# Kernel tuning notes

Hardware: AMD Instinct MI355X
Metric: run time of the kernel (lower is better)

## Reference

```python
"""Hybrid decoder block: Hymba-style meta tokens, Conformer macaron SwiGLU FFNs, and a
Griffin-style gated parallel merge of two token mixers (Conformer convolution module and
S5 diagonal complex state-space layer).

Inputs:  x (BATCH, SEQ, D_MODEL) float32 plus learned parameters (per-layer tensors carry
         a leading DEPTH axis; meta tokens and final norm are shared).
Output:  (BATCH, SEQ, D_MODEL); the 16 meta-token positions are dropped.
All mixing is causal: the depthwise convolution is left-padded and the SSM is a forward scan.
"""
import math
import jax, jax.numpy as jnp
from jax import lax

D_MODEL = 1024
BATCH = 4
SEQ = 4096
DEPTH = 1

N_META = 16
D_FF = 2816
D_CONV = 512
CONV_WIDTH = 31
D_SSM = 512
SSM_GROUP = 16
N_SSM_GROUPS = D_SSM // SSM_GROUP
SSM_STATE = 64
N_BRANCHES = 2
D_IN = 2 * D_CONV + D_SSM + N_BRANCHES * D_MODEL
DT_MIN = 1e-3
DT_MAX = 1e-1
EPS = 1e-6


def rms_norm(x, g):
    xf = x.astype(jnp.float32)
    y = xf * lax.rsqrt(jnp.mean(xf * xf, axis=-1, keepdims=True) + EPS)
    return (y * g.astype(jnp.float32)).astype(x.dtype)


def swiglu_ffn(x, w1, w3, w2):
    return (jax.nn.silu(x @ w1) * (x @ w3)) @ w2


def conformer_conv_branch(a, dw, dw_b, ln_g, ln_b, w_proj):
    """a: (B, L, 2*D_CONV) pointwise-projected input -> (B, L, D_MODEL)."""
    v, g = jnp.split(a, 2, axis=-1)
    z = v * jax.nn.sigmoid(g)
    z = lax.conv_general_dilated(
        z, dw[:, None, :].astype(z.dtype), window_strides=(1,),
        padding=((CONV_WIDTH - 1, 0),),
        dimension_numbers=("NWC", "WIO", "NWC"),
        feature_group_count=D_CONV) + dw_b
    zf = z.astype(jnp.float32)
    mu = jnp.mean(zf, axis=-1, keepdims=True)
    var = jnp.mean(jnp.square(zf - mu), axis=-1, keepdims=True)
    zf = (zf - mu) * lax.rsqrt(var + EPS) * ln_g.astype(jnp.float32) + ln_b.astype(jnp.float32)
    z = jax.nn.silu(zf).astype(a.dtype)
    return z @ w_proj


def s5_branch(u, lam_re, lam_im, log_dt, b_re, b_im, c_re, c_im, d_skip, w_v, w_g):
    """u: (B, L, D_SSM) -> (B, L, D_MODEL). Grouped MIMO complex-diagonal SSM, ZOH, then GLU."""
    bsz, seq_len, _ = u.shape
    uf = u.astype(jnp.float32).reshape(bsz, seq_len, N_SSM_GROUPS, SSM_GROUP)
    lam = lax.complex(lam_re.astype(jnp.float32), lam_im.astype(jnp.float32))
    dt = jnp.exp(log_dt.astype(jnp.float32))[:, None]
    lam_bar = jnp.exp(lam * dt)
    b = lax.complex(b_re.astype(jnp.float32), b_im.astype(jnp.float32))
    b_bar = ((lam_bar - 1.0) / lam)[..., None] * b
    bu = jnp.einsum("blgh,gph->blgp", uf.astype(jnp.complex64), b_bar)
    a = jnp.broadcast_to(lam_bar, bu.shape)

    def combine(e1, e2):
        a1, s1 = e1
        a2, s2 = e2
        return a1 * a2, a2 * s1 + s2

    _, states = lax.associative_scan(combine, (a, bu), axis=1)
    c = lax.complex(c_re.astype(jnp.float32), c_im.astype(jnp.float32))
    y = jnp.einsum("blgp,ghp->blgh", states, c).real \
        + d_skip.astype(jnp.float32).reshape(N_SSM_GROUPS, SSM_GROUP) * uf
    y = jax.nn.gelu(y.reshape(bsz, seq_len, D_SSM)).astype(u.dtype)
    return (y @ w_v) * jax.nn.sigmoid(y @ w_g)


def setup_inputs(seed: int = 0) -> dict:
    key = jax.random.key(seed)
    ks = jax.random.split(key, 32)
    f32 = jnp.float32
    nrm = lambda k, shape, scale: jax.random.normal(k, shape, f32) * scale
    gain = lambda k, shape: 1.0 + 0.02 * jax.random.normal(k, shape, f32)
    G, P, H = N_SSM_GROUPS, SSM_STATE, SSM_GROUP
    n_idx = jnp.arange(P, dtype=f32)
    return {
        "x": nrm(ks[0], (BATCH, SEQ, D_MODEL), 1.0),
        "meta_tokens": nrm(ks[1], (N_META, D_MODEL), 1.0),
        "ffn1_norm": gain(ks[2], (DEPTH, D_MODEL)),
        "ffn1_w1": nrm(ks[3], (DEPTH, D_MODEL, D_FF), D_MODEL ** -0.5),
        "ffn1_w3": nrm(ks[4], (DEPTH, D_MODEL, D_FF), D_MODEL ** -0.5),
        "ffn1_w2": nrm(ks[5], (DEPTH, D_FF, D_MODEL), D_FF ** -0.5),
        "mix_norm": gain(ks[6], (DEPTH, D_MODEL)),
        "w_in": nrm(ks[7], (DEPTH, D_MODEL, D_IN), D_MODEL ** -0.5),
        "b_gate": nrm(ks[8], (DEPTH, N_BRANCHES * D_MODEL), 0.01),
        "conv_dw": nrm(ks[9], (DEPTH, CONV_WIDTH, D_CONV), CONV_WIDTH ** -0.5),
        "conv_dw_b": nrm(ks[10], (DEPTH, D_CONV), 0.01),
        "conv_ln_g": gain(ks[11], (DEPTH, D_CONV)),
        "conv_ln_b": nrm(ks[12], (DEPTH, D_CONV), 0.01),
        "conv_proj": nrm(ks[13], (DEPTH, D_CONV, D_MODEL), D_CONV ** -0.5),
        "ssm_lam_re": -0.5 + 0.01 * jax.random.normal(ks[14], (DEPTH, G, P), f32),
        "ssm_lam_im": math.pi * n_idx + 0.01 * jax.random.normal(ks[15], (DEPTH, G, P), f32),
        "ssm_log_dt": jax.random.uniform(ks[16], (DEPTH, G), f32,
                                         minval=math.log(DT_MIN), maxval=math.log(DT_MAX)),
        "ssm_b_re": nrm(ks[17], (DEPTH, G, P, H), (2.0 * H) ** -0.5),
        "ssm_b_im": nrm(ks[18], (DEPTH, G, P, H), (2.0 * H) ** -0.5),
        "ssm_c_re": nrm(ks[19], (DEPTH, G, H, P), (2.0 * P) ** -0.5),
        "ssm_c_im": nrm(ks[20], (DEPTH, G, H, P), (2.0 * P) ** -0.5),
        "ssm_d": nrm(ks[21], (DEPTH, D_SSM), 1.0),
        "ssm_w_v": nrm(ks[22], (DEPTH, D_SSM, D_MODEL), D_SSM ** -0.5),
        "ssm_w_g": nrm(ks[23], (DEPTH, D_SSM, D_MODEL), D_SSM ** -0.5),
        "w_out": nrm(ks[24], (DEPTH, D_MODEL, D_MODEL), D_MODEL ** -0.5),
        "ffn2_norm": gain(ks[25], (DEPTH, D_MODEL)),
        "ffn2_w1": nrm(ks[26], (DEPTH, D_MODEL, D_FF), D_MODEL ** -0.5),
        "ffn2_w3": nrm(ks[27], (DEPTH, D_MODEL, D_FF), D_MODEL ** -0.5),
        "ffn2_w2": nrm(ks[28], (DEPTH, D_FF, D_MODEL), D_FF ** -0.5),
        "final_norm": gain(ks[29], (D_MODEL,)),
    }


def reference(x, meta_tokens, ffn1_norm, ffn1_w1, ffn1_w3, ffn1_w2, mix_norm, w_in, b_gate,
              conv_dw, conv_dw_b, conv_ln_g, conv_ln_b, conv_proj,
              ssm_lam_re, ssm_lam_im, ssm_log_dt, ssm_b_re, ssm_b_im, ssm_c_re, ssm_c_im,
              ssm_d, ssm_w_v, ssm_w_g, w_out, ffn2_norm, ffn2_w1, ffn2_w3, ffn2_w2, final_norm):
    bsz = x.shape[0]
    meta = jnp.broadcast_to(meta_tokens[None].astype(x.dtype), (bsz, N_META, D_MODEL))
    h = jnp.concatenate([meta, x], axis=1)
    for l in range(DEPTH):
        h = h + 0.5 * swiglu_ffn(rms_norm(h, ffn1_norm[l]), ffn1_w1[l], ffn1_w3[l], ffn1_w2[l])
        u = rms_norm(h, mix_norm[l])
        proj = u @ w_in[l]
        conv_in, ssm_in, gate_in = jnp.split(proj, [2 * D_CONV, 2 * D_CONV + D_SSM], axis=-1)
        y_conv = conformer_conv_branch(conv_in, conv_dw[l], conv_dw_b[l], conv_ln_g[l],
                                       conv_ln_b[l], conv_proj[l])
        y_ssm = s5_branch(ssm_in, ssm_lam_re[l], ssm_lam_im[l], ssm_log_dt[l], ssm_b_re[l],
                          ssm_b_im[l], ssm_c_re[l], ssm_c_im[l], ssm_d[l], ssm_w_v[l], ssm_w_g[l])
        g_conv, g_ssm = jnp.split(jax.nn.sigmoid(gate_in + b_gate[l]), 2, axis=-1)
        h = h + (g_conv * y_conv + g_ssm * y_ssm) @ w_out[l]
        h = h + 0.5 * swiglu_ffn(rms_norm(h, ffn2_norm[l]), ffn2_w1[l], ffn2_w3[l], ffn2_w2[l])
    h = rms_norm(h, final_norm)
    return h[:, N_META:]
```

## Files before the change

kernel.hip:

```cpp
#include <hip/hip_runtime.h>
#include <cstdio>
#include <cstdint>

#ifndef MK_N_LAUNCHES
#define MK_N_LAUNCHES 1
#endif
#ifndef DUPK
#define DUPK -1
#endif

__device__ __forceinline__ int lane_id_opaque() { int l; asm volatile("v_mbcnt_lo_u32_b32 %0, -1, 0\n\tv_mbcnt_hi_u32_b32 %0, -1, %0" : "=v"(l)); return l; }
namespace pg8 {
#define PG8_LAS __attribute__((address_space(3)))
typedef unsigned short bf16_t;
typedef short bf16x8 __attribute__((ext_vector_type(8)));
typedef float f32x4 __attribute__((ext_vector_type(4)));
typedef unsigned u32x4 __attribute__((ext_vector_type(4)));
constexpr int BM = 256, BK = 64, HALF = 128, HTB = HALF * BK * 2, STAGE_BYTES = 8 * HTB, NXCD = 8, WGM = 8;

__host__ __device__ __forceinline__ int lds_byte(int r, int c) { const int st = (r >> 4) * 2 + (c >> 5), rr = r & 15, cc = c & 31, ob = rr * 64 + cc * 2; return st * 1024 + (ob ^ (((ob >> 9) & 1) << 5)); }
__host__ __device__ __forceinline__ void stage_rc(int b, int& R, int& C) { const int st = b / 1024, sb = b % 1024, swz = sb ^ (((sb >> 9) & 1) << 5); R = (st >> 1) * 16 + swz / 64; C = (st & 1) * 32 + (swz % 64) / 2; }
__host__ __device__ __forceinline__ int perm32(int rho) { const int n = rho >> 4, i = rho & 15; return 8 * (i >> 2) + 4 * n + (i & 3); }

struct Unit { int pm, pn, kind; const char* A; const char* B; };
struct Gemm { int lda, ldb, K; };

__device__ __forceinline__ bool static_tile(int i, int G, int c, int nM, int nN, int& pm, int& pn) {
    const int nwg = nM * nN; const long L = (long)i * G + c; if (L >= nwg) return false;
    int wgid = (int)L; { const int q = nwg / NXCD, r = nwg % NXCD, xcd = wgid % NXCD, off = wgid / NXCD; wgid = (xcd < r ? xcd * (q + 1) : r * (q + 1) + (xcd - r) * q) + off; }
    const int nig = WGM * nN, gid = wgid / nig, fm = gid * WGM, gsz = (nM - fm) < WGM ? (nM - fm) : WGM;
    pm = fm + ((wgid % nig) % gsz); pn = (wgid % nig) / gsz; return true;
}
struct GridOrder {
    int nM, nN, G, c; const char* A; const char* B; size_t tA, tB;
    __device__ __forceinline__ bool next(int i, Unit& u) const { int pm, pn; if (!static_tile(i, G, c, nM, nN, pm, pn)) return false; u.pm = pm; u.pn = pn; u.kind = 0; u.A = A + (size_t)pm * tA; u.B = B + (size_t)pn * tB; return true; }
    __device__ __forceinline__ void a_ready(const Unit&) const {}
    __device__ __forceinline__ void done(const Unit&) const {}
};

__device__ __forceinline__ unsigned cvt_pk_bf16(float lo, float hi) { unsigned r; asm volatile("v_cvt_pk_bf16_f32 %0, %1, %2" : "=v"(r) : "v"(lo), "v"(hi)); return r; }

template <class Epi, class Sched>
__device__ __forceinline__ void gemm_phase(PG8_LAS unsigned char* lds, const int wid  , const Gemm g, const Sched& S, const Epi& E) {
    const int lane = lane_id_opaque(), tid = wid * 64 + lane, wr = wid >> 2, wc = wid & 3, fr = lane & 15, fq = lane >> 4;
    const int K = g.K, nt = K / BK;
    unsigned voffA[2], voffB[2];
#pragma unroll
    for (int i = 0; i < 2; ++i) { int R, C; stage_rc(tid * 16 + i * 8192, R, C); const int Rb = (R & ~31) + perm32(R & 31);
        voffA[i] = (unsigned)(R * g.lda + C) * 2u; voffB[i] = (unsigned)(Rb * g.ldb + C) * 2u; }
    const size_t kstep = (size_t)(BK * 2);
    const size_t hstepA = (size_t)HALF * g.lda * 2, hstepB = (size_t)HALF * g.ldb * 2;
    const unsigned ldsw = (unsigned)wid * 1024u;
    const int aoff = lds_byte(wr * 64 + fr, fq * 8), boff = lds_byte(wc * 32 + fr, fq * 8);
#define PG8_SA(b, h) (((b) * 2 + (h)) * HTB)
#define PG8_SB(b, h) ((4 + (b) * 2 + (h)) * HTB)
#define PG8_STAGE(bufoff, gbase, voff) do { _Pragma("unroll") for (int _i = 0; _i < 2; ++_i) \
        __builtin_amdgcn_global_load_lds((const unsigned*)((const char*)(gbase) + (voff)[_i]), (PG8_LAS unsigned*)(lds + (bufoff) + ldsw + _i * 8192), 16, 0, 0); } while (0)
#define PG8_LDA(dst, b, h) do { _Pragma("unroll") for (int m = 0; m < 4; ++m) _Pragma("unroll") for (int k = 0; k < 2; ++k) dst[m][k] = *(const PG8_LAS bf16x8*)(lds + PG8_SA(b, h) + aoff + m * 2048 + k * 1024); } while (0)
#define PG8_LDB(dst, b, h) do { _Pragma("unroll") for (int n = 0; n < 2; ++n) _Pragma("unroll") for (int k = 0; k < 2; ++k) dst[n][k] = *(const PG8_LAS bf16x8*)(lds + PG8_SB(b, h) + boff + n * 2048 + k * 1024); } while (0)
#define PG8_MMA(ai, bj, At, Bt) do { __builtin_amdgcn_s_setprio(1); _Pragma("unroll") for (int m = 0; m < 4; ++m) _Pragma("unroll") for (int n = 0; n < 2; ++n) _Pragma("unroll") for (int k = 0; k < 2; ++k) \
        acc[ai][bj][m][n] = __builtin_amdgcn_mfma_f32_16x16x32_bf16(Bt[n][k], At[m][k], acc[ai][bj][m][n], 0, 0, 0); __builtin_amdgcn_s_setprio(0); } while (0)
#define PG8_WAIT_V(n) asm volatile("s_waitcnt vmcnt(" #n ")" ::: "memory")
#define PG8_WAIT_L(n) asm volatile("s_waitcnt lgkmcnt(" #n ")" ::: "memory")
#define PG8_BAR __builtin_amdgcn_s_barrier()
#define PG8_SCHED __builtin_amdgcn_sched_barrier(0)
    Unit cur, nxt; int ui = 0;
    if (!S.next(0, cur)) return;
    f32x4 acc[2][2][4][2];
#pragma unroll
    for (int a = 0; a < 2; ++a)
#pragma unroll
        for (int b = 0; b < 2; ++b)
#pragma unroll
            for (int m = 0; m < 4; ++m)
#pragma unroll
                for (int n = 0; n < 2; ++n) acc[a][b][m][n] = (f32x4){0.f, 0.f, 0.f, 0.f};
    bf16x8 At[4][2], B0[2][2], B1[2][2];
    const char* cA = cur.A; const char* cB = cur.B;
    S.a_ready(cur);
    PG8_STAGE(PG8_SB(0, 0), cB, voffB); PG8_STAGE(PG8_SB(0, 1), cB + hstepB, voffB); PG8_STAGE(PG8_SA(0, 0), cA, voffA); PG8_STAGE(PG8_SA(0, 1), cA + hstepA, voffA);
    if (wr == 1) PG8_BAR;
    PG8_WAIT_V(2); PG8_BAR;
    PG8_STAGE(PG8_SB(1, 0), cB + kstep, voffB); PG8_STAGE(PG8_SA(1, 0), cA + kstep, voffA); PG8_STAGE(PG8_SB(1, 1), cB + hstepB + kstep, voffB);
    PG8_WAIT_V(6); PG8_BAR;
    for (;;) {
        const bool has_next = S.next(ui + 1, nxt);
        const char* nA = has_next ? nxt.A : cA; const char* nB = has_next ? nxt.B : cB;
        for (int t = 0; t < nt; t += 2) {
            const bool last = (t == nt - 2);
            const char* a1 = cA + (size_t)(t + 1) * kstep;
            const char* a2 = last ? nA : cA + (size_t)(t + 2) * kstep; const char* b2 = last ? nB : cB + (size_t)(t + 2) * kstep;
            const char* a3 = a2 + kstep; const char* b3 = b2 + kstep;
            if (last && has_next) S.a_ready(nxt);
            PG8_LDB(B0, 0, 0); PG8_LDB(B1, 0, 1); PG8_SCHED; PG8_LDA(At, 0, 0); PG8_STAGE(PG8_SA(1, 1), a1 + hstepA, voffA);
            PG8_WAIT_V(8); PG8_WAIT_L(0); PG8_BAR; PG8_MMA(0, 0, At, B0); PG8_MMA(0, 1, At, B1); PG8_BAR; PG8_SCHED;
            PG8_LDA(At, 0, 1); PG8_STAGE(PG8_SB(0, 0), b2, voffB); PG8_STAGE(PG8_SB(0, 1), b2 + hstepB, voffB); PG8_STAGE(PG8_SA(0, 0), a2, voffA);
            PG8_WAIT_V(8); PG8_WAIT_L(0); PG8_BAR; PG8_MMA(1, 0, At, B0); PG8_MMA(1, 1, At, B1); PG8_BAR; PG8_SCHED;
            PG8_LDB(B0, 1, 0); PG8_LDB(B1, 1, 1); PG8_SCHED; PG8_LDA(At, 1, 0); PG8_STAGE(PG8_SA(0, 1), a2 + hstepA, voffA);
            PG8_WAIT_V(8); PG8_WAIT_L(0); PG8_BAR; PG8_MMA(0, 0, At, B0); PG8_MMA(0, 1, At, B1); PG8_BAR; PG8_SCHED;
            PG8_LDA(At, 1, 1); PG8_STAGE(PG8_SB(1, 0), b3, voffB); PG8_STAGE(PG8_SB(1, 1), b3 + hstepB, voffB); PG8_STAGE(PG8_SA(1, 0), a3, voffA);
            PG8_WAIT_V(8); PG8_WAIT_L(0); PG8_BAR; PG8_MMA(1, 0, At, B0); PG8_MMA(1, 1, At, B1); PG8_BAR; PG8_SCHED;
        }
        if (wr == 0) PG8_BAR;
        E(acc, cur, wr, wc); S.done(cur);
        if (!has_next) break;
#pragma unroll
        for (int a = 0; a < 2; ++a)
#pragma unroll
            for (int b = 0; b < 2; ++b)
#pragma unroll
                for (int m = 0; m < 4; ++m)
#pragma unroll
                    for (int n = 0; n < 2; ++n) acc[a][b][m][n] = (f32x4){0.f, 0.f, 0.f, 0.f};
        cur = nxt; cA = nA; cB = nB; ++ui;
        if (wr == 1) PG8_BAR;
    }
    PG8_WAIT_V(0);
    PG8_BAR;
#undef PG8_SA
#undef PG8_SB
#undef PG8_STAGE
#undef PG8_LDA
#undef PG8_LDB
#undef PG8_MMA
#undef PG8_WAIT_V
#undef PG8_WAIT_L
#undef PG8_BAR
#undef PG8_SCHED
}
}

constexpr int NWAVES = 8;
constexpr int D = 1024, BATCH = 4, SEQ = 4096, NMETA = 16, DFF = 2816, DCONV = 512, CWID = 31, DSSM = 512, HG = 16, NG = 32, PS = 64;
constexpr int DIN = 2 * DCONV + DSSM + 2 * D;
constexpr int M = BATCH * SEQ;
constexpr int NCH = M / 16;
constexpr int UXK = 384;
constexpr float EPS = 1e-6f;
constexpr int PER_PHASE = 10;
constexpr int N_LAUNCHES = MK_N_LAUNCHES;

constexpr size_t MiB = 1u << 20;
constexpr size_t WS_CTL = 0, CTL_ZERO_BYTES = 1 * MiB;
constexpr size_t WS_BS2 = 1 * MiB;
constexpr size_t WS_WSI = 7 * MiB;
constexpr size_t WS_SMALL = 9 * MiB;
constexpr size_t WS_LAMC = WS_SMALL;
constexpr size_t WS_SMETA = WS_SMALL + 16384;
constexpr size_t WS_SS0 = WS_SMALL + 32768;
constexpr size_t WS_HIDM = WS_SMALL + 32768 + 4 * 65536;
constexpr size_t WS_H1M = WS_HIDM + 16 * DFF * 4;
constexpr size_t WS_SSD = WS_H1M + 16 * D * 4;
constexpr size_t WS_W13A = 11 * MiB, WS_W2A = 22 * MiB, WS_WIN = 28 * MiB, WS_WCAT = 35 * MiB, WS_WOUT = 38 * MiB, WS_W13B = 40 * MiB, WS_W2B = 51 * MiB;
constexpr size_t WS_AB = 57 * MiB;
constexpr size_t WS_H1 = 89 * MiB;
constexpr size_t WS_HID = 153 * MiB;
constexpr size_t WS_Z = WS_HID;
constexpr size_t WS_UX = WS_HID + 17 * MiB;
constexpr size_t WS_ZC = WS_HID + 42 * MiB;
constexpr size_t WS_Y = WS_HID + 58 * MiB;
constexpr size_t WS_MC = WS_HID;
constexpr size_t WS_S = WS_HID + 74 * MiB;
constexpr size_t WS_END = 256 * MiB;
static_assert(WS_SSD + 65536 <= WS_W13A, "small tables");
static_assert(WS_W2B + (size_t)D * DFF * 2 <= WS_AB && WS_AB + (size_t)M * D * 2 <= WS_H1 && WS_H1 + (size_t)M * D * 4 <= WS_HID, "ws map 1");
static_assert(WS_Z + (size_t)(M + 16) * DCONV * 2 <= WS_UX && WS_UX + (size_t)NG * (NCH + 1) * UXK * 2 <= WS_ZC && WS_ZC + (size_t)M * DCONV * 2 <= WS_Y && WS_Y + (size_t)M * DSSM * 2 <= WS_S, "ws map 2");
static_assert(WS_MC + (size_t)M * D * 2 <= WS_ZC, "MC overlay");
static_assert(WS_HID + (size_t)M * DFF * 2 <= WS_END && WS_S + (size_t)NCH * NG * 128 * 4 <= WS_END, "ws end");
static_assert(WS_W13A + (size_t)2 * DFF * D * 2 <= WS_W2A && WS_W2A + (size_t)D * DFF * 2 <= WS_WIN && WS_WIN + (size_t)DIN * D * 2 <= WS_WCAT && WS_WCAT + (size_t)3072 * 512 * 2 <= WS_WOUT && WS_WOUT + (size_t)D * D * 2 <= WS_W13B && WS_W13B + (size_t)2 * DFF * D * 2 <= WS_W2B, "weights");
static_assert(WS_BS2 + (size_t)NG * 256 * UXK * 2 <= WS_WSI && WS_WSI + (size_t)NG * 128 * 256 * 2 <= WS_SMALL, "ssm mats");
constexpr int CW_BAR = 4096;
constexpr int CW_FIN = 16384;

constexpr int RING_OFF = 0, RING_BYTES = 131072;
constexpr int LDSCTL_OFF = RING_BYTES, MISC_OFF = LDSCTL_OFF + 320;
constexpr int LDS_BYTES = 147456;

#define GAS __attribute__((address_space(1)))
#define LAS __attribute__((address_space(3)))
typedef unsigned short bf16;
typedef unsigned v4u __attribute__((ext_vector_type(4)));
typedef unsigned v2u __attribute__((ext_vector_type(2)));
typedef float f32x4 __attribute__((ext_vector_type(4)));
typedef float f32x2 __attribute__((ext_vector_type(2)));
typedef short bf16x8 __attribute__((ext_vector_type(8)));
typedef GAS unsigned gu32;
#define RLX_AGENT __ATOMIC_RELAXED, __HIP_MEMORY_SCOPE_AGENT
#define LDS_WAIT() asm volatile("s_waitcnt lgkmcnt(0)" ::: "memory")
#define VM_WAIT() asm volatile("s_waitcnt vmcnt(0)" ::: "memory")
__device__ __forceinline__ unsigned f2bf(float f) { unsigned u = __builtin_bit_cast(unsigned, f); return (u + 0x7fffu + ((u >> 16) & 1u)) >> 16; }
__device__ __forceinline__ unsigned pk2(float lo, float hi) { return f2bf(lo) | (f2bf(hi) << 16); }
__device__ __forceinline__ float bf2f(unsigned h) { return __builtin_bit_cast(float, h << 16); }
__device__ __forceinline__ float fsigmoid(float x) { return __builtin_amdgcn_rcpf(1.f + __builtin_amdgcn_exp2f(-1.44269504089f * x)); }
__device__ __forceinline__ float fsilu(float x) { return x * fsigmoid(x); }
__device__ __forceinline__ float fgelu_tanh(float x) { return x * fsigmoid(1.5957691216f * (x + 0.044715f * x * x * x)); }
__device__ __forceinline__ float wave_sum(float v) {
#pragma unroll
    for (int o = 1; o < 64; o <<= 1) v += __shfl_xor(v, o);
    return v;
}

#define XB_TMO      128
#define XB_XCNT(j)  (256  + 64 * (j))
#define XB_XSUB(j)  (1280 + 64 * (j))
#define XB_XGEN(j)  (2304 + 64 * (j))
#define XB_TOP      3328
#define XB_TOPGEN   3392
#define XCD_BAR_WORDS 3456
#define XB_SPIN_CAP (1u << 18)
__device__ __forceinline__ unsigned xb_ld(unsigned* p)              { return __hip_atomic_load(p, __ATOMIC_RELAXED, __HIP_MEMORY_SCOPE_AGENT); }
__device__ __forceinline__ unsigned xb_add(unsigned* p, unsigned v) { return __hip_atomic_fetch_add(p, v, __ATOMIC_RELAXED, __HIP_MEMORY_SCOPE_AGENT); }
__device__ __forceinline__ unsigned xb_xcc_id() { return (unsigned)__builtin_amdgcn_s_getreg((3 << 11) | 20) & 0xFu; }
#define XB_SPIN(cond, bar) do { unsigned _sp = 0; while (cond) { __builtin_amdgcn_s_sleep(1); \
    if ((++_sp & 255u) == 0u) { if (xb_ld(&(bar)[XB_TMO])) break; if (_sp > XB_SPIN_CAP) { atomicAdd(&(bar)[XB_TMO], 1u); break; } } } } while (0)
struct XcdBarrier { unsigned* bar; unsigned x; volatile LAS unsigned* st; };
__device__ __forceinline__ XcdBarrier xcd_barrier_post(unsigned* bar, volatile LAS unsigned* st) {
    XcdBarrier b; b.bar = bar; b.x = xb_xcc_id(); b.st = st;
    if (threadIdx.x == 0) (void)xb_add(&bar[XB_XCNT(b.x)], 1u);
    return b;
}
__device__ __forceinline__ void xcd_barrier_complete(unsigned* bar, unsigned x, unsigned& nloc, unsigned& nx) {
    const unsigned G = gridDim.x * gridDim.y * gridDim.z;
    unsigned sum, cnt, mine, sp = 0u;
    for (;;) {
        sum = 0u; cnt = 0u; mine = 0u;
#pragma unroll
        for (unsigned j = 0; j < 16; ++j) { const unsigned c = xb_ld(&bar[XB_XCNT(j)]); sum += c; cnt += (c > 0u) ? 1u : 0u; mine = (j == x) ? c : mine; }
        if (sum == G) break;
        __builtin_amdgcn_s_sleep(1);
        if ((++sp & 255u) == 0u) { if (xb_ld(&bar[XB_TMO])) break; if (sp > XB_SPIN_CAP) { atomicAdd(&bar[XB_TMO], 1u); break; } }
    }
    nloc = mine > 0u ? mine : 1u; nx = cnt > 0u ? cnt : 1u;
}
__device__ __forceinline__ void xcd_barrier(const XcdBarrier& b) {
    asm volatile("s_waitcnt vmcnt(0)" ::: "memory");
    __syncthreads();
    if (threadIdx.x == 0) {
        unsigned* bar = b.bar;
        __builtin_amdgcn_s_waitcnt(0);
        unsigned nloc = b.st[0], nx = b.st[1];
        if (nloc == 0u) { xcd_barrier_complete(bar, b.x, nloc, nx); b.st[0] = nloc; b.st[1] = nx; }
        const unsigned old = xb_add(&bar[XB_XSUB(b.x)], 1u);
        const unsigned gen = old / nloc;
        if (old + 1u == (gen + 1u) * nloc) {
            __builtin_amdgcn_fence(__ATOMIC_RELEASE, "agent");
            asm volatile("s_waitcnt vmcnt(0)" ::: "memory");
            const unsigned og = xb_add(&bar[XB_TOP], 1u);
            const unsigned tg = og / nx;
            if (og + 1u == (tg + 1u) * nx) xb_add(&bar[XB_TOPGEN], 1u);
            else XB_SPIN(xb_ld(&bar[XB_TOPGEN]) == tg, bar);
            __builtin_amdgcn_fence(__ATOMIC_ACQUIRE, "agent");
            xb_add(&bar[XB_XGEN(b.x)], 1u);
            asm volatile("s_waitcnt vmcnt(0)" ::: "memory");
        } else {
            XB_SPIN(xb_ld(&bar[XB_XGEN(b.x)]) == gen, bar);
            __builtin_amdgcn_fence(__ATOMIC_ACQUIRE, "agent");
            asm volatile("s_waitcnt vmcnt(0)" ::: "memory");
        }
    }
    __syncthreads();
}

struct Args { const float* in[30]; float* out; unsigned char* ws; int ph_lo, ph_hi, li, dupk; };
struct Frame {
    LAS unsigned char* lds; volatile LAS unsigned* MISC; gu32* ctl;
    int tid, lane, wave, vcu, G;
    float* out; unsigned char* ws;
};
enum { I_X = 0, I_META, I_F1N, I_F1W1, I_F1W3, I_F1W2, I_MIXN, I_WIN, I_BGATE, I_DW, I_DWB, I_LNG, I_LNB, I_CPROJ, I_LRE, I_LIM, I_LDT, I_BRE, I_BIM, I_CRE, I_CIM, I_SD, I_WV, I_WG, I_WOUT, I_F2N, I_F2W1, I_F2W3, I_F2W2, I_FINN };

using pg8::Unit; using pg8::cvt_pk_bf16;
__device__ __forceinline__ v4u pack8(const f32x4 a, const f32x4 b) { v4u w; w.x = cvt_pk_bf16(a[0], a[1]); w.y = cvt_pk_bf16(a[2], a[3]); w.z = cvt_pk_bf16(b[0], b[1]); w.w = cvt_pk_bf16(b[2], b[3]); return w; }
__device__ __forceinline__ void unpack8(const v4u w, float (&o)[8]) { o[0] = bf2f(w.x & 0xffffu); o[1] = bf2f(w.x >> 16); o[2] = bf2f(w.y & 0xffffu); o[3] = bf2f(w.y >> 16); o[4] = bf2f(w.z & 0xffffu); o[5] = bf2f(w.z >> 16); o[6] = bf2f(w.w & 0xffffu); o[7] = bf2f(w.w >> 16); }
__device__ __forceinline__ float rs_of(const float* SS, int row) { return 1.0f / sqrtf(SS[row] * (1.0f / D) + EPS); }

struct EpiSwiglu {
    bf16* HID; const float* SS;
    __device__ __forceinline__ void operator()(const f32x4 (&acc)[2][2][4][2], const Unit& u, int wr, int wc) const {
        const int lane_ = lane_id_opaque(), fr = lane_ & 15, fq = lane_ >> 4;
        const int row0 = u.pm * 256 + wr * 64 + fr, col0 = u.pn * 128 + wc * 32 + 8 * fq;
#pragma unroll
        for (int ai = 0; ai < 2; ++ai)
#pragma unroll
            for (int m = 0; m < 4; ++m) { const int row = row0 + ai * 128 + m * 16; const float rs = rs_of(SS, row);
                f32x4 o0, o1;
#pragma unroll
                for (int j = 0; j < 4; ++j) { o0[j] = fsilu(acc[ai][0][m][0][j] * rs) * (acc[ai][1][m][0][j] * rs); o1[j] = fsilu(acc[ai][0][m][1][j] * rs) * (acc[ai][1][m][1][j] * rs); }
                *(v4u*)(HID + (size_t)row * DFF + col0) = pack8(o0, o1); }
    }
};
template <bool RBF16> struct EpiResid {
    const void* R; bf16* OB; float* SS; float alpha;
    __device__ __forceinline__ void operator()(const f32x4 (&acc)[2][2][4][2], const Unit& u, int wr, int wc) const {
        const int lane_ = lane_id_opaque(), fr = lane_ & 15, fq = lane_ >> 4;
        const int row0 = u.pm * 256 + wr * 64 + fr, col0 = u.pn * 256 + wc * 32 + 8 * fq;
#pragma unroll
        for (int ai = 0; ai < 2; ++ai)
#pragma unroll
            for (int m = 0; m < 4; ++m) { const int row = row0 + ai * 128 + m * 16; float ss = 0.f;
#pragma unroll
                for (int bj = 0; bj < 2; ++bj) { const size_t off = (size_t)row * D + col0 + bj * 128; f32x4 r0, r1;
                    if (RBF16) { float t[8]; unpack8(*(const v4u*)((const bf16*)R + off), t); r0 = (f32x4){t[0], t[1], t[2], t[3]}; r1 = (f32x4){t[4], t[5], t[6], t[7]}; }
                    else { r0 = *(const f32x4*)((const float*)R + off); r1 = *(const f32x4*)((const float*)R + off + 4); }
                    const f32x4 o0 = r0 + acc[ai][bj][m][0] * alpha, o1 = r1 + acc[ai][bj][m][1] * alpha;
                    *(v4u*)(OB + off) = pack8(o0, o1);
                    ss += (o0[0] * o0[0] + o0[1] * o0[1]) + (o0[2] * o0[2] + o0[3] * o0[3]) + (o1[0] * o1[0] + o1[1] * o1[1]) + (o1[2] * o1[2] + o1[3] * o1[3]); }
                ss += __shfl_xor(ss, 16); ss += __shfl_xor(ss, 32);
                if (fq == 0) atomicAdd(SS + row, ss);
                asm volatile("" ::: "memory"); }
    }
};
struct EpiFinal {
    const bf16* R; float* OUT; float* SS; unsigned* cnt; const float* gain; float alpha;
    __device__ __forceinline__ void operator()(f32x4 (&acc)[2][2][4][2], const Unit& u, int wr, int wc) const {
        const int lane_ = lane_id_opaque(), fr = lane_ & 15, fq = lane_ >> 4;
        const int row0 = u.pm * 256 + wr * 64 + fr, col0 = u.pn * 256 + wc * 32 + 8 * fq;
#pragma unroll
        for (int ai = 0; ai < 2; ++ai)
#pragma unroll
            for (int m = 0; m < 4; ++m) { const int row = row0 + ai * 128 + m * 16; float ss = 0.f;
#pragma unroll
                for (int bj = 0; bj < 2; ++bj) { const size_t off = (size_t)row * D + col0 + bj * 128; float t[8]; unpack8(*(const v4u*)(R + off), t);
                    const f32x4 o0 = (f32x4){t[0], t[1], t[2], t[3]} + acc[ai][bj][m][0] * alpha, o1 = (f32x4){t[4], t[5], t[6], t[7]} + acc[ai][bj][m][1] * alpha;
                    acc[ai][bj][m][0] = o0; acc[ai][bj][m][1] = o1;
                    ss += (o0[0] * o0[0] + o0[1] * o0[1]) + (o0[2] * o0[2] + o0[3] * o0[3]) + (o1[0] * o1[0] + o1[1] * o1[1]) + (o1[2] * o1[2] + o1[3] * o1[3]); }
                ss += __shfl_xor(ss, 16); ss += __shfl_xor(ss, 32);
                if (fq == 0) atomicAdd(SS + row, ss);
                asm volatile("" ::: "memory"); }
        asm volatile("s_waitcnt vmcnt(0)" ::: "memory");
        unsigned* cw = cnt + 64 * u.pm;
        if (lane_ == 0) __hip_atomic_fetch_add(cw, 1u, __ATOMIC_RELAXED, __HIP_MEMORY_SCOPE_AGENT);
        { unsigned sp = 0; while ((unsigned)__builtin_amdgcn_readfirstlane((int)__hip_atomic_load(cw, __ATOMIC_RELAXED, __HIP_MEMORY_SCOPE_AGENT)) < 32u) { __builtin_amdgcn_s_sleep(2); if (++sp > (1u << 20)) break; } }
        f32x4 g[2][2];
#pragma unroll
        for (int bj = 0; bj < 2; ++bj) { g[bj][0] = *(const f32x4*)(gain + col0 + bj * 128); g[bj][1] = *(const f32x4*)(gain + col0 + bj * 128 + 4); }
#pragma unroll
        for (int ai = 0; ai < 2; ++ai)
#pragma unroll
            for (int m = 0; m < 4; ++m) { const int row = row0 + ai * 128 + m * 16;
                float tot = 0.f; if (fq == 0) tot = __hip_atomic_fetch_add(SS + row, 0.0f, __ATOMIC_RELAXED, __HIP_MEMORY_SCOPE_AGENT);
                tot = __shfl(tot, fr);
                const float rs = 1.0f / sqrtf(tot * (1.0f / D) + EPS);
#pragma unroll
                for (int bj = 0; bj < 2; ++bj) { const size_t off = (size_t)row * D + col0 + bj * 128;
                    *(f32x4*)(OUT + off) = acc[ai][bj][m][0] * rs * g[bj][0]; *(f32x4*)(OUT + off + 4) = acc[ai][bj][m][1] * rs * g[bj][1]; }
                asm volatile("" ::: "memory"); }
    }
};
struct EpiMix {
    const float* SS; bf16* Z; bf16* UX; bf16* G; const float* bgate;
    __device__ __forceinline__ void operator()(const f32x4 (&acc)[2][2][4][2], const Unit& u, int wr, int wc) const {
        const int lane_ = lane_id_opaque(), fr = lane_ & 15, fq = lane_ >> 4;
        const int row0 = u.pm * 256 + wr * 64 + fr;
        if (u.pn < 4) {
            const int col0 = u.pn * 128 + wc * 32 + 8 * fq;
#pragma unroll
            for (int ai = 0; ai < 2; ++ai)
#pragma unroll
                for (int m = 0; m < 4; ++m) { const int row = row0 + ai * 128 + m * 16; const float rs = rs_of(SS, row); f32x4 o0, o1;
#pragma unroll
                    for (int j = 0; j < 4; ++j) { o0[j] = (acc[ai][0][m][0][j] * rs) * fsigmoid(acc[ai][1][m][0][j] * rs); o1[j] = (acc[ai][0][m][1][j] * rs) * fsigmoid(acc[ai][1][m][1][j] * rs); }
                    *(v4u*)(Z + (size_t)row * DCONV + col0) = pack8(o0, o1); }
        } else if (u.pn < 6) {
#pragma unroll
            for (int ai = 0; ai < 2; ++ai)
#pragma unroll
                for (int m = 0; m < 4; ++m) { const int row = row0 + ai * 128 + m * 16; const float rs = rs_of(SS, row); const int ci = row >> 4, tt = row & 15;
#pragma unroll
                    for (int bj = 0; bj < 2; ++bj) { const int c = (u.pn - 4) * 256 + bj * 128 + wc * 32 + 8 * fq, g = c >> 4, h0 = c & 15;
                        *(v4u*)(UX + ((size_t)(g * (NCH + 1) + ci) * UXK + tt * 16 + h0)) = pack8(acc[ai][bj][m][0] * rs, acc[ai][bj][m][1] * rs); } }
        } else {
#pragma unroll
            for (int bj = 0; bj < 2; ++bj) { const int c = (u.pn - 6) * 256 + bj * 128 + wc * 32 + 8 * fq;
                const f32x4 b0 = *(const f32x4*)(bgate + c), b1 = *(const f32x4*)(bgate + c + 4);
#pragma unroll
                for (int ai = 0; ai < 2; ++ai)
#pragma unroll
                    for (int m = 0; m < 4; ++m) { const int row = row0 + ai * 128 + m * 16; const float rs = rs_of(SS, row); f32x4 o0, o1;
#pragma unroll
                        for (int j = 0; j < 4; ++j) { o0[j] = fsigmoid(acc[ai][bj][m][0][j] * rs + b0[j]); o1[j] = fsigmoid(acc[ai][bj][m][1][j] * rs + b1[j]); }
                        *(v4u*)(G + (size_t)row * 2048 + c) = pack8(o0, o1); } }
        }
    }
};
struct EpiSsmY {
    const bf16* UX; const float* dskip; bf16* Y;
    __device__ __forceinline__ void operator()(const f32x4 (&acc)[2][2][4][2], const Unit& u, int wr, int wc) const {
        const int lane_ = lane_id_opaque(), fr = lane_ & 15, fq = lane_ >> 4;
        const int b = u.pm, g = u.pn, h0 = 8 * (fq & 1);
        const f32x4 d0 = *(const f32x4*)(dskip + g * 16 + h0), d1 = *(const f32x4*)(dskip + g * 16 + h0 + 4);
#pragma unroll
        for (int ai = 0; ai < 2; ++ai)
#pragma unroll
            for (int m = 0; m < 4; ++m) { const int r = ai * 128 + wr * 64 + m * 16 + fr;
#pragma unroll
                for (int bj = 0; bj < 2; ++bj) { const int tt = 8 * bj + 2 * wc + (fq >> 1);
                    float uu[8]; unpack8(*(const v4u*)(UX + ((size_t)(g * (NCH + 1) + b * 256 + r) * UXK + tt * 16 + h0)), uu);
                    f32x4 o0, o1;
#pragma unroll
                    for (int j = 0; j < 4; ++j) { o0[j] = fgelu_tanh(acc[ai][bj][m][0][j] + d0[j] * uu[j]); o1[j] = fgelu_tanh(acc[ai][bj][m][1][j] + d1[j] * uu[4 + j]); }
                    *(v4u*)(Y + ((size_t)(b * SEQ + r * 16 + tt) * DSSM + g * 16 + h0)) = pack8(o0, o1); }
                asm volatile("" ::: "memory"); }
    }
};
struct EpiMerge {
    const bf16* G; bf16* MC; bf16* MG;
    __device__ __forceinline__ void operator()(const f32x4 (&acc)[2][2][4][2], const Unit& u, int wr, int wc) const {
        const int lane_ = lane_id_opaque(), fr = lane_ & 15, fq = lane_ >> 4;
        const int row0 = u.pm * 256 + wr * 64 + fr;
        if (u.kind == 0) {
#pragma unroll
            for (int ai = 0; ai < 2; ++ai)
#pragma unroll
                for (int m = 0; m < 4; ++m) { const int row = row0 + ai * 128 + m * 16;
#pragma unroll
                    for (int bj = 0; bj < 2; ++bj) { const int c = u.pn * 256 + bj * 128 + wc * 32 + 8 * fq;
                        float gg[8]; unpack8(*(const v4u*)(G + (size_t)row * 2048 + c), gg); f32x4 o0, o1;
#pragma unroll
                        for (int j = 0; j < 4; ++j) { o0[j] = gg[j] * acc[ai][bj][m][0][j]; o1[j] = gg[4 + j] * acc[ai][bj][m][1][j]; }
                        *(v4u*)(MC + (size_t)row * D + c) = pack8(o0, o1); } }
        } else {
            const int c = u.pn * 256 + (u.kind - 1) * 128 + wc * 32 + 8 * fq;
#pragma unroll
            for (int ai = 0; ai < 2; ++ai)
#pragma unroll
                for (int m = 0; m < 4; ++m) { const int row = row0 + ai * 128 + m * 16;
                    float gg[8], mc[8]; unpack8(*(const v4u*)(G + (size_t)row * 2048 + D + c), gg); unpack8(*(const v4u*)(MC + (size_t)row * D + c), mc); f32x4 o0, o1;
#pragma unroll
                    for (int j = 0; j < 4; ++j) { o0[j] = mc[j] + gg[j] * (acc[ai][0][m][0][j] * fsigmoid(acc[ai][1][m][0][j])); o1[j] = mc[4 + j] + gg[4 + j] * (acc[ai][0][m][1][j] * fsigmoid(acc[ai][1][m][1][j])); }
                    *(v4u*)(MG + (size_t)row * D + c) = pack8(o0, o1); }
        }
    }
};
struct SsmOrder {
    int G, c; const char* UX; const char* BS2;
    __device__ __forceinline__ bool next(int i, Unit& u) const { const int L = i * G + c; if (L >= BATCH * NG) return false; const int b = L / NG, g = L % NG; u.pm = b; u.pn = g; u.kind = 0;
        u.A = UX + ((size_t)(g * (NCH + 1) + b * 256) * UXK) * 2; u.B = BS2 + (size_t)g * 256 * UXK * 2; return true; }
    __device__ __forceinline__ void a_ready(const Unit&) const {}
    __device__ __forceinline__ void done(const Unit&) const {}
};
struct MergeOrder {
    int G, c; const char* ZC; const char* Y; const char* WCAT;
    __device__ __forceinline__ bool next(int i, Unit& u) const { int pm, pn; const int su = i / 3, k = i - 3 * su; if (!pg8::static_tile(su, G, c, M / 256, D / 256, pm, pn)) return false; u.pm = pm; u.pn = pn; u.kind = k;
        u.A = (k == 0 ? ZC : Y) + (size_t)pm * 256 * 512 * 2; u.B = WCAT + (size_t)(k == 0 ? pn * 256 : 1024 + (2 * pn + k - 1) * 256) * 512 * 2; return true; }
    __device__ __forceinline__ void a_ready(const Unit&) const {}
    __device__ __forceinline__ void done(const Unit& u) const { if (u.kind == 0) asm volatile("s_waitcnt vmcnt(0)" ::: "memory"); }
};

__device__ __forceinline__ void p0_transpose_item(const float* W, int K, int N, bf16* WT, const float* gain, LAS float* scr, int k0, int n0, int drow0, int lane) {
    float v[32];
    const float* src = W + (size_t)(k0 + (lane >> 5)) * N + n0 + (lane & 31);
#pragma unroll
    for (int i = 0; i < 32; ++i) v[i] = src[(size_t)(2 * i) * N];
#pragma unroll
    for (int i = 0; i < 32; ++i) scr[(2 * i + (lane >> 5)) * 33 + (lane & 31)] = v[i];
    LDS_WAIT(); asm volatile("" ::: "memory");
    const int c = lane & 7;
    f32x4 g0 = (f32x4){1.f, 1.f, 1.f, 1.f}, g1 = g0; if (gain) { g0 = *(const f32x4*)(gain + k0 + 8 * c); g1 = *(const f32x4*)(gain + k0 + 8 * c + 4); }
#pragma unroll
    for (int j = 0; j < 4; ++j) { const int n = (lane >> 3) + 8 * j; const LAS float* s = scr + (8 * c) * 33 + n;
        v4u o; o.x = pk2(s[0 * 33] * g0[0], s[1 * 33] * g0[1]); o.y = pk2(s[2 * 33] * g0[2], s[3 * 33] * g0[3]); o.z = pk2(s[4 * 33] * g1[0], s[5 * 33] * g1[1]); o.w = pk2(s[6 * 33] * g1[2], s[7 * 33] * g1[3]);
        *(GAS v4u*)(WT + (size_t)(drow0 + n) * K + k0 + 8 * c) = o; }
    LDS_WAIT(); asm volatile("" ::: "memory");
}
__device__ __forceinline__ int glu_row(int n) { return 256 * (n >> 7) + (n & 127); }

constexpr int I_UP = (D / 64) * (DFF / 32), I_DN = (DFF / 64) * (D / 32), I_INP = (D / 64) * (DIN / 32), I_CP = (DCONV / 64) * (D / 32), I_WO = (D / 64) * (D / 32);
constexpr int T_W13A = 2 * I_UP, T_W2A = T_W13A + I_DN, T_WIN = T_W2A + I_INP, T_WCAT = T_WIN + 3 * I_CP, T_WOUT = T_WCAT + I_WO, T_W13B = T_WOUT + 2 * I_UP, T_W2B = T_W13B + I_DN;
__device__ __forceinline__ void weight_item(const Args& args, unsigned char* ws, LAS float* scr, int it, int lane) {
    if (it < T_W13A || (it >= T_WOUT && it < T_W13B)) { const bool second = it >= T_WOUT; int r = it - (second ? T_WOUT : 0); const int which = r / I_UP; r -= which * I_UP; const int nblk = DFF / 32, k0 = 64 * (r / nblk), n0 = 32 * (r % nblk);
        const float* W = second ? (which ? args.in[I_F2W3] : args.in[I_F2W1]) : (which ? args.in[I_F1W3] : args.in[I_F1W1]);
        p0_transpose_item(W, D, DFF, (bf16*)(ws + (second ? WS_W13B : WS_W13A)), second ? args.in[I_F2N] : args.in[I_F1N], scr, k0, n0, glu_row(n0) + which * 128, lane); return; }
    if (it < T_W2A || it >= T_W13B) { const bool second = it >= T_W13B; const int r = it - (second ? T_W13B : T_W13A); const int nblk = D / 32, k0 = 64 * (r / nblk), n0 = 32 * (r % nblk);
        p0_transpose_item(second ? args.in[I_F2W2] : args.in[I_F1W2], DFF, D, (bf16*)(ws + (second ? WS_W2B : WS_W2A)), nullptr, scr, k0, n0, n0, lane); return; }
    if (it < T_WIN) { const int r = it - T_W2A; const int nblk = DIN / 32, k0 = 64 * (r / nblk), n0 = 32 * (r % nblk);
        const int dr = n0 < 512 ? glu_row(n0) : n0 < 1024 ? glu_row(n0 - 512) + 128 : n0;
        p0_transpose_item(args.in[I_WIN], D, DIN, (bf16*)(ws + WS_WIN), args.in[I_MIXN], scr, k0, n0, dr, lane); return; }
    if (it < T_WCAT) { int r = it - T_WIN; const int which = r / I_CP; r -= which * I_CP; const int nblk = D / 32, k0 = 64 * (r / nblk), n0 = 32 * (r % nblk);
        const int dr = which == 0 ? n0 : 1024 + glu_row(n0) + (which == 2 ? 128 : 0);
        p0_transpose_item(which == 0 ? args.in[I_CPROJ] : which == 1 ? args.in[I_WV] : args.in[I_WG], DCONV, D, (bf16*)(ws + WS_WCAT), nullptr, scr, k0, n0, dr, lane); return; }
    { const int r = it - T_WCAT; const int nblk = D / 32, k0 = 64 * (r / nblk), n0 = 32 * (r % nblk); p0_transpose_item(args.in[I_WOUT], D, D, (bf16*)(ws + WS_WOUT), nullptr, scr, k0, n0, n0, lane); }
}

__device__ __forceinline__ void ssm_prep_job(Frame& F, const Args& args, int g) {
    LAS f32x2* lamP = (LAS f32x2*)(F.lds + RING_OFF);
    LAS f32x2* Bb = lamP + 17 * 64;
    LAS f32x2* Cc = Bb + 64 * 16;
    LAS float* Kk = (LAS float*)(Cc + 16 * 64);
    const float* lam_re = args.in[I_LRE]; const float* lam_im = args.in[I_LIM]; const float* log_dt = args.in[I_LDT];
    const float* b_re = args.in[I_BRE]; const float* b_im = args.in[I_BIM]; const float* c_re = args.in[I_CRE]; const float* c_im = args.in[I_CIM];
    const int tid = F.tid;
    const float dt = expf(log_dt[g]);
    if (tid < 64) { const int p = tid; const float a = lam_re[g * PS + p] * dt, bb = lam_im[g * PS + p] * dt, ea = expf(a), sb = sinf(bb), cb = cosf(bb);
        const float lx = ea * cb, ly = ea * sb; float px = 1.f, py = 0.f;
        for (int k = 0; k <= 16; ++k) { lamP[k * 64 + p] = (f32x2){px, py}; const float nx = px * lx - py * ly, ny = px * ly + py * lx; px = nx; py = ny; } }
    for (int i = tid; i < 1024; i += 512) { const int p = i >> 4;
        const float lr = lam_re[g * PS + p], li = lam_im[g * PS + p], a = lr * dt, bb = li * dt, ea = expf(a), sb = sinf(bb), cb = cosf(bb), sh = sinf(0.5f * bb);
        const float nr = expm1f(a) * cb - 2.f * sh * sh, ni = ea * sb, den = 1.f / (lr * lr + li * li), fr_ = (nr * lr + ni * li) * den, fi_ = (ni * lr - nr * li) * den;
        const float br = b_re[(size_t)g * 1024 + i], bi = b_im[(size_t)g * 1024 + i];
        Bb[i] = (f32x2){fr_ * br - fi_ * bi, fr_ * bi + fi_ * br};
        Cc[i] = (f32x2){c_re[(size_t)g * 1024 + i], c_im[(size_t)g * 1024 + i]}; }
    __syncthreads();
    {
        const int k = tid >> 5, h = (tid >> 1) & 15, hh = (tid & 1) * 8; float sum[8];
#pragma unroll
        for (int j = 0; j < 8; ++j) sum[j] = 0.f;
#pragma unroll 4
        for (int p = 0; p < 64; ++p) { const f32x2 c = Cc[h * 64 + p], l = lamP[k * 64 + p]; const float er = c.x * l.x - c.y * l.y, ei = c.x * l.y + c.y * l.x;
#pragma unroll
            for (int j = 0; j < 8; j += 2) { const f32x4 bb = *(const LAS f32x4*)(Bb + p * 16 + hh + j); sum[j] += er * bb[0] - ei * bb[1]; sum[j + 1] += er * bb[2] - ei * bb[3]; } }
#pragma unroll
        for (int j = 0; j < 8; ++j) Kk[(k << 8) + (h << 4) + hh + j] = sum[j];
    }
    __syncthreads();
    GAS unsigned* bs2 = (GAS unsigned*)(F.ws + WS_BS2) + (size_t)g * 256 * (UXK / 2);
    for (int i = tid; i < 256 * (UXK / 2); i += 512) { const int n = i / (UXK / 2), kp = (i % (UXK / 2)) * 2, t = n >> 4, h = n & 15; float v0, v1;
        if (kp < 256) { const int s = kp >> 4, hp = kp & 15; const bool on = s <= t; const int kb = (((t - s) & 15) << 8) + (h << 4) + hp; v0 = on ? Kk[kb] : 0.f; v1 = on ? Kk[kb + 1] : 0.f; }
        else { const int p = (kp - 256) >> 1; const f32x2 c = Cc[h * 64 + p], l = lamP[(t + 1) * 64 + p]; v0 = c.x * l.x - c.y * l.y; v1 = -(c.x * l.y + c.y * l.x); }
        bs2[i] = pk2(v0, v1); }
    GAS unsigned* wsi = (GAS unsigned*)(F.ws + WS_WSI) + (size_t)g * 128 * 128;
    for (int i = tid; i < 128 * 128; i += 512) { const int n = i >> 7, kp = (i & 127) * 2, p = n >> 1, c = n & 1, s = kp >> 4, h = kp & 15;
        const f32x2 l = lamP[(15 - s) * 64 + p], b0 = Bb[p * 16 + h], b1 = Bb[p * 16 + h + 1];
        const float v0 = c ? (l.x * b0.y + l.y * b0.x) : (l.x * b0.x - l.y * b0.y), v1 = c ? (l.x * b1.y + l.y * b1.x) : (l.x * b1.x - l.y * b1.y);
        wsi[i] = pk2(v0, v1); }
    if (tid < 64) ((GAS f32x2*)(F.ws + WS_LAMC))[g * 64 + tid] = lamP[16 * 64 + tid];
    __syncthreads();
}

template <int NS, bool NORM, class Fn>
__device__ __forceinline__ void meta_job(Frame& F, const float* A, int K, const bf16* Bt0, const bf16* Bt1, const Fn& fn) {
    LAS float* red = (LAS float*)(F.lds + RING_OFF);
    LAS float* rsc = red + 8 * 16 * 32;
    const int lane = F.lane, w = F.wave, fr = lane & 15, fq = lane >> 4;
    if (NORM) {
#pragma unroll
        for (int rr = 0; rr < 2; ++rr) { const int row = 2 * w + rr; float s = 0.f; for (int c = lane; c < D; c += 64) { const float v = A[(size_t)row * K + c]; s += v * v; } s = wave_sum(s); if (lane == 0) rsc[row] = 1.0f / sqrtf(s * (1.0f / D) + EPS); }
    } else if (F.tid < 16) rsc[F.tid] = 1.f;
    f32x4 acc[NS];
#pragma unroll
    for (int s = 0; s < NS; ++s) acc[s] = (f32x4){0.f, 0.f, 0.f, 0.f};
    const int kw = K / 8, kbase = w * kw;
#pragma unroll 4
    for (int k = kbase; k < kbase + kw; k += 32) {
        const f32x4 a0 = *(const f32x4*)(A + (size_t)fr * K + k + 8 * fq), a1 = *(const f32x4*)(A + (size_t)fr * K + k + 8 * fq + 4);
        const v4u ap = pack8(a0, a1); const bf16x8 af = __builtin_bit_cast(bf16x8, ap);
#pragma unroll
        for (int s = 0; s < NS; ++s) { const bf16x8 bf = *(const bf16x8*)((s == 0 ? Bt0 : Bt1) + (size_t)fr * K + k + 8 * fq); acc[s] = __builtin_amdgcn_mfma_f32_16x16x32_bf16(bf, af, acc[s], 0, 0, 0); } }
#pragma unroll
    for (int s = 0; s < NS; ++s) *(LAS f32x4*)(red + (w * 16 + fr) * 32 + s * 16 + 4 * fq) = acc[s];
    __syncthreads();
    if (F.tid < 256) { const int rr = F.tid >> 4, j = F.tid & 15; float v0 = 0.f, v1 = 0.f;
#pragma unroll
        for (int ww = 0; ww < 8; ++ww) { v0 += red[(ww * 16 + rr) * 32 + j]; if (NS > 1) v1 += red[(ww * 16 + rr) * 32 + 16 + j]; }
        const float sc = rsc[rr]; fn(rr, j, v0 * sc, v1 * sc); }
    __syncthreads();
}

constexpr int WSI_PITCH = 528;
constexpr int SMETA_OFF = LDSCTL_OFF + 1024;
__device__ __forceinline__ void ssm_pre_job(Frame& F, int b, int g) {
    const int lane = F.lane, w = F.wave, tid = F.tid, fr = lane & 15, fq = lane >> 4;
    LAS unsigned char* Bl = F.lds + RING_OFF;
    LAS f32x2* Sl = (LAS f32x2*)(F.lds + RING_OFF);
    LAS float* smeta = (LAS float*)(F.lds + SMETA_OFF);
    bf16* UX = (bf16*)(F.ws + WS_UX); const bf16* Wg = (const bf16*)(F.ws + WS_WSI) + (size_t)g * 128 * 256;
    { v4u v[8];
#pragma unroll
      for (int i = 0; i < 8; ++i) { const int idx = tid + 512 * i; v[i] = *(const v4u*)(Wg + (size_t)(idx >> 5) * 256 + (idx & 31) * 8); }
#pragma unroll
      for (int i = 0; i < 8; ++i) { const int idx = tid + 512 * i; *(LAS v4u*)(Bl + (idx >> 5) * WSI_PITCH + (idx & 31) * 16) = v[i]; } }
    const bf16* Ab = UX + (size_t)(g * (NCH + 1) + 256 * b + 32 * w) * UXK;
    bf16x8 a[2][8], am[8];
#pragma unroll
    for (int mt = 0; mt < 2; ++mt)
#pragma unroll
        for (int ks = 0; ks < 8; ++ks) a[mt][ks] = *(const bf16x8*)(Ab + (size_t)(16 * mt + fr) * UXK + 32 * ks + 8 * fq);
    if (w == 7) {
#pragma unroll
        for (int ks = 0; ks < 8; ++ks) am[ks] = *(const bf16x8*)(UX + (size_t)(g * (NCH + 1) + NCH) * UXK + 32 * ks + 8 * fq); }
    f32x4 acc[2][8], accm[8];
#pragma unroll
    for (int nt = 0; nt < 8; ++nt) { acc[0][nt] = (f32x4){0.f, 0.f, 0.f, 0.f}; acc[1][nt] = acc[0][nt]; accm[nt] = acc[0][nt]; }
    __syncthreads();
#pragma unroll
    for (int ks = 0; ks < 8; ++ks)
#pragma unroll
        for (int nt = 0; nt < 8; ++nt) { const bf16x8 bfr = *(const LAS bf16x8*)(Bl + (16 * nt + fr) * WSI_PITCH + (32 * ks + 8 * fq) * 2);
            acc[0][nt] = __builtin_amdgcn_mfma_f32_16x16x32_bf16(bfr, a[0][ks], acc[0][nt], 0, 0, 0); acc[1][nt] = __builtin_amdgcn_mfma_f32_16x16x32_bf16(bfr, a[1][ks], acc[1][nt], 0, 0, 0);
            if (w == 7) accm[nt] = __builtin_amdgcn_mfma_f32_16x16x32_bf16(bfr, am[ks], accm[nt], 0, 0, 0); }
    __syncthreads();
#pragma unroll
    for (int mt = 0; mt < 2; ++mt)
#pragma unroll
        for (int nt = 0; nt < 8; ++nt) *(LAS f32x4*)(Sl + (32 * w + 16 * mt + fr) * 64 + 8 * nt + 2 * fq) = acc[mt][nt];
    if (w == 7 && fr == 0) {
#pragma unroll
        for (int nt = 0; nt < 8; ++nt) *(LAS f32x4*)(smeta + 16 * nt + 4 * fq) = accm[nt]; }
    __syncthreads();
    if (w == 0) { const f32x2 lc = ((const f32x2*)(F.ws + WS_LAMC))[g * 64 + lane]; f32x2 x = *(const LAS f32x2*)(smeta + 2 * lane);
        unsigned* xp = (unsigned*)(UX + (size_t)(g * (NCH + 1) + b * 256) * UXK + 256) + lane;
#pragma unroll 8
        for (int ci = 0; ci < 256; ++ci) { xp[(size_t)ci * (UXK / 2)] = cvt_pk_bf16(x.x, x.y); const f32x2 s = Sl[ci * 64 + lane]; const float nx = lc.x * x.x - lc.y * x.y + s.x, ny = lc.x * x.y + lc.y * x.x + s.y; x.x = nx; x.y = ny; }
        VM_WAIT(); }
    __syncthreads();
}

__device__ __forceinline__ void conv_job(Frame& F, const Args& args, int jt) {
    LAS unsigned char* zs = F.lds + RING_OFF;
    LAS float* cs = (LAS float*)(F.lds + RING_OFF + 62 * 1024);
    const bf16* Z = (const bf16*)(F.ws + WS_Z); bf16* ZC = (bf16*)(F.ws + WS_ZC);
    const int tid = F.tid, row0 = 32 * jt, b = row0 / SEQ, t0 = row0 % SEQ;
    { v4u v[8];
#pragma unroll
      for (int it = 0; it < 8; ++it) { const int i = tid + 512 * it, ri = i >> 6, cb = (i & 63) * 16, ti = t0 - 30 + ri; v[it] = (v4u){0u, 0u, 0u, 0u};
          if (i < 62 * 64) { if (ti >= 0) v[it] = *(const v4u*)((const char*)Z + (size_t)(b * SEQ + ti) * 1024 + cb); else if (ti >= -NMETA) v[it] = *(const v4u*)((const char*)Z + (size_t)(M + NMETA + ti) * 1024 + cb); } }
#pragma unroll
      for (int it = 0; it < 8; ++it) { const int i = tid + 512 * it; if (i < 62 * 64) *(LAS v4u*)(zs + (i >> 6) * 1024 + (i & 63) * 16) = v[it]; } }
    const int cp = tid & 255, th = tid >> 8;
    const float* dw = args.in[I_DW]; f32x2 wgt[CWID];
#pragma unroll
    for (int k = 0; k < CWID; ++k) wgt[k] = *(const f32x2*)(dw + k * DCONV + 2 * cp);
    const f32x2 bias = *(const f32x2*)(args.in[I_DWB] + 2 * cp);
    __syncthreads();
#pragma unroll 1
    for (int hf = 0; hf < 2; ++hf) {
        f32x2 acc[8];
#pragma unroll
        for (int t = 0; t < 8; ++t) acc[t] = bias;
        const LAS unsigned char* zb = zs + (16 * th + 8 * hf) * 1024 + 4 * cp;
#pragma unroll
        for (int i = 0; i < 38; ++i) { const unsigned zz = *(const LAS unsigned*)(zb + i * 1024); const float z0 = bf2f(zz & 0xffffu), z1 = bf2f(zz >> 16);
#pragma unroll
            for (int t = 0; t < 8; ++t) { const int k = i - t; if (k >= 0 && k < CWID) { acc[t].x += wgt[k].x * z0; acc[t].y += wgt[k].y * z1; } } }
#pragma unroll
        for (int t = 0; t < 8; ++t) *(LAS f32x2*)(cs + (16 * th + 8 * hf + t) * 512 + 2 * cp) = acc[t];
    }
    __syncthreads();
    const int lane = F.lane, w = F.wave;
    const f32x4 g0 = *(const f32x4*)(args.in[I_LNG] + 4 * lane), g1 = *(const f32x4*)(args.in[I_LNG] + 256 + 4 * lane), b0 = *(const f32x4*)(args.in[I_LNB] + 4 * lane), b1 = *(const f32x4*)(args.in[I_LNB] + 256 + 4 * lane);
#pragma unroll
    for (int q = 0; q < 4; ++q) { const int t = 4 * w + q; const f32x4 x0 = *(const LAS f32x4*)(cs + t * 512 + 4 * lane), x1 = *(const LAS f32x4*)(cs + t * 512 + 256 + 4 * lane);
        const float mu = wave_sum((x0[0] + x0[1]) + (x0[2] + x0[3]) + (x1[0] + x1[1]) + (x1[2] + x1[3])) * (1.f / DCONV);
        const f32x4 d0 = x0 - mu, d1 = x1 - mu;
        const float var = wave_sum((d0[0] * d0[0] + d0[1] * d0[1]) + (d0[2] * d0[2] + d0[3] * d0[3]) + (d1[0] * d1[0] + d1[1] * d1[1]) + (d1[2] * d1[2] + d1[3] * d1[3])) * (1.f / DCONV);
        const float rstd = 1.0f / sqrtf(var + EPS); f32x4 o0 = d0 * rstd * g0 + b0, o1 = d1 * rstd * g1 + b1;
#pragma unroll
        for (int j = 0; j < 4; ++j) { o0[j] = fsilu(o0[j]); o1[j] = fsilu(o1[j]); }
        bf16* zr = ZC + (size_t)(row0 + t) * DCONV;
        *(v2u*)(zr + 4 * lane) = (v2u){cvt_pk_bf16(o0[0], o0[1]), cvt_pk_bf16(o0[2], o0[3])}; *(v2u*)(zr + 256 + 4 * lane) = (v2u){cvt_pk_bf16(o1[0], o1[1]), cvt_pk_bf16(o1[2], o1[3])}; }
    __syncthreads();
}

__global__ void __launch_bounds__(NWAVES * 64, 2) hyb_fwd(Args args) {
    extern __shared__ __attribute__((aligned(16))) unsigned char lds[];
    Frame F;
    F.lds = (LAS unsigned char*)lds; F.MISC = (volatile LAS unsigned*)(F.lds + MISC_OFF);
    F.wave = __builtin_amdgcn_readfirstlane((int)threadIdx.x >> 6); F.lane = lane_id_opaque(); F.tid = F.wave * 64 + F.lane;
    F.G = gridDim.x; { const int bx = blockIdx.x; F.vcu = (F.G % 8 == 0) ? (bx % 8) * (F.G / 8) + bx / 8 : bx; }
    F.ws = args.ws; F.out = args.out; F.ctl = (gu32*)(args.ws + WS_CTL);
    for (int u = F.tid; u < (LDS_BYTES - LDSCTL_OFF) / 4; u += NWAVES * 64) ((LAS unsigned*)(F.lds + LDSCTL_OFF))[u] = 0u;
    __syncthreads();
    const int bli = (N_LAUNCHES == PER_PHASE) ? 0 : args.li;
    XcdBarrier bar; bar.bar = (unsigned*)(F.ctl + CW_BAR) + bli * XCD_BAR_WORDS; bar.x = 0; bar.st = nullptr;
    if (N_LAUNCHES != PER_PHASE) bar = xcd_barrier_post((unsigned*)(F.ctl + CW_BAR) + bli * XCD_BAR_WORDS, F.MISC + 8);
    const int lo = args.ph_lo, hi = args.ph_hi;
#ifndef PHMASK
#define PHMASK 0x7ff
#endif
#define IN(k) (((PHMASK >> (k)) & 1) && lo <= (k) && (k) < hi)
#define SEAM(k) do { if (IN(k) && IN((k) + 1)) xcd_barrier(bar); F.lane = lane_id_opaque(); F.tid = F.wave * 64 + F.lane; } while (0)
    unsigned char* ws = F.ws;
    bf16* W13A = (bf16*)(ws + WS_W13A); bf16* W2A = (bf16*)(ws + WS_W2A); bf16* WIN = (bf16*)(ws + WS_WIN); bf16* WCAT = (bf16*)(ws + WS_WCAT); bf16* WOUT = (bf16*)(ws + WS_WOUT);
    bf16* W13B = (bf16*)(ws + WS_W13B); bf16* W2B = (bf16*)(ws + WS_W2B);
    bf16* AB = (bf16*)(ws + WS_AB); bf16* H1B = (bf16*)(ws + WS_H1); bf16* H2B = (bf16*)(ws + WS_H1 + 32 * MiB); bf16* HID = (bf16*)(ws + WS_HID);
    bf16* Zb = (bf16*)(ws + WS_Z); bf16* UXb = (bf16*)(ws + WS_UX); bf16* ZCb = (bf16*)(ws + WS_ZC); bf16* Yb = (bf16*)(ws + WS_Y); bf16* MCb = (bf16*)(ws + WS_MC);
    float* SS0 = (float*)(ws + WS_SS0); float* SS1 = SS0 + M; float* SS2 = SS1 + M; float* SS3 = SS2 + M;
    float* HIDM = (float*)(ws + WS_HIDM); float* H1M = (float*)(ws + WS_H1M); float* SSD = (float*)(ws + WS_SSD);
    bf16* Gb = (bf16*)F.out;
    const int bx = (int)blockIdx.x;
    const int gw = F.vcu * NWAVES + F.wave, NGW = F.G * NWAVES;
    const int lb = bx - F.G / 2;
    const int lgw = lb * NWAVES + F.wave, NLGW = (F.G - F.G / 2) * NWAVES;

    if (IN(0)) {
        LAS float* scr = (LAS float*)(F.lds + RING_OFF + F.wave * 16384);
        for (int it = gw; it < T_W13A; it += NGW) weight_item(args, ws, scr, it, F.lane);
        for (int m = gw; m < M; m += NGW) { const GAS f32x4* xr = (const GAS f32x4*)(args.in[I_X] + (size_t)m * D) + F.lane; f32x4 v[4]; float s = 0.f;
#pragma unroll
            for (int j = 0; j < 4; ++j) { v[j] = xr[64 * j]; s += (v[j].x * v[j].x + v[j].y * v[j].y) + (v[j].z * v[j].z + v[j].w * v[j].w); }
            s = wave_sum(s);
            GAS v2u* o8 = (GAS v2u*)(AB + (size_t)m * D) + F.lane;
#pragma unroll
            for (int j = 0; j < 4; ++j) o8[64 * j] = (v2u){pk2(v[j].x, v[j].y), pk2(v[j].z, v[j].w)};
            if (F.lane == 0) { SS0[m] = s; SS1[m] = 0.f; SS2[m] = 0.f; SS3[m] = 0.f; } }
    }
    SEAM(0);
    if (IN(1)) {
        pg8::Gemm g{D, D, D}; pg8::GridOrder S{M / 256, 2 * DFF / 256, F.G, bx, (const char*)AB, (const char*)W13A, (size_t)256 * D * 2, (size_t)256 * D * 2};
        EpiSwiglu E{HID, SS0};
        pg8::gemm_phase(F.lds + RING_OFF, F.wave, g, S, E);
        if (lb >= 0) {
            F.lane = lane_id_opaque(); F.tid = F.wave * 64 + F.lane;
            if (lb < NG) ssm_prep_job(F, args, lb);
            for (int j = lb - NG; j >= 0 && j < DFF / 16; j += F.G - F.G / 2 - NG) { float* hm = HIDM; const int c0 = 16 * j; const bf16* b0 = W13A + (size_t)glu_row(c0) * D;
                meta_job<2, true>(F, args.in[I_META], D, b0, b0 + (size_t)128 * D, [=](int r, int jj, float a, float b) { hm[r * DFF + c0 + jj] = fsilu(a) * b; }); }
            LAS float* scr = (LAS float*)(F.lds + RING_OFF + F.wave * 16384);
            for (int it = T_W13A + lgw; it < T_WIN; it += NLGW) weight_item(args, ws, scr, it, F.lane);
        }
    }
    SEAM(1);
    if (IN(2)) {
        pg8::Gemm g{DFF, DFF, DFF}; pg8::GridOrder S{M / 256, D / 256, F.G, bx, (const char*)HID, (const char*)W2A, (size_t)256 * DFF * 2, (size_t)256 * DFF * 2};
        EpiResid<true> E{AB, H1B, (args.dupk == 2) ? SSD : SS1, 0.5f};
        pg8::gemm_phase(F.lds + RING_OFF, F.wave, g, S, E);
        F.lane = lane_id_opaque(); F.tid = F.wave * 64 + F.lane;
        for (int j = bx; j < D / 16; j += F.G) { float* hm = H1M; const float* mt = args.in[I_META]; const int c0 = 16 * j;
            meta_job<1, false>(F, HIDM, DFF, W2A + (size_t)c0 * DFF, nullptr, [=](int r, int jj, float a, float) { hm[r * D + c0 + jj] = mt[r * D + c0 + jj] + 0.5f * a; }); }
    }
    SEAM(2);
    if (IN(3)) {
        pg8::Gemm g{D, D, D}; pg8::GridOrder S{M / 256, DIN / 256, F.G, bx, (const char*)H1B, (const char*)WIN, (size_t)256 * D * 2, (size_t)256 * D * 2};
        EpiMix E{SS1, Zb, UXb, Gb, args.in[I_BGATE]};
        pg8::gemm_phase(F.lds + RING_OFF, F.wave, g, S, E);
        if (lb >= 0) {
            F.lane = lane_id_opaque(); F.tid = F.wave * 64 + F.lane;
            for (int j = lb; j < 64; j += F.G - F.G / 2) {
                if (j < 32) { bf16* zz = Zb; const int c0 = 16 * j; const bf16* b0 = WIN + (size_t)glu_row(c0) * D;
                    meta_job<2, true>(F, H1M, D, b0, b0 + (size_t)128 * D, [=](int r, int jj, float a, float b) { zz[(size_t)(M + r) * DCONV + c0 + jj] = (bf16)f2bf(a * fsigmoid(b)); });
                } else { bf16* ux = UXb; const int gg = j - 32;
                    meta_job<1, true>(F, H1M, D, WIN + (size_t)(1024 + 16 * gg) * D, nullptr, [=](int r, int jj, float a, float) { ux[(size_t)(gg * (NCH + 1) + NCH) * UXK + r * 16 + jj] = (bf16)f2bf(a); }); }
            }
            LAS float* scr = (LAS float*)(F.lds + RING_OFF + F.wave * 16384);
            for (int it = T_WIN + lgw; it < T_W2B; it += NLGW) weight_item(args, ws, scr, it, F.lane);
        }
    }
    SEAM(3);
    if (IN(4)) {
        if (bx < BATCH * NG) {
            ssm_pre_job(F, bx / NG, bx % NG);
            pg8::Gemm g{UXK, UXK, UXK}; SsmOrder S{1 << 20, bx, (const char*)UXb, (const char*)(ws + WS_BS2)};
            EpiSsmY E{UXb, args.in[I_SD], Yb};
            pg8::gemm_phase(F.lds + RING_OFF, F.wave, g, S, E);
            F.lane = lane_id_opaque(); F.tid = F.wave * 64 + F.lane;
            conv_job(F, args, bx);
        } else {
            for (int j = bx; j < 512; j += F.G - BATCH * NG) conv_job(F, args, j);
        }
    }
    SEAM(4);
    if (IN(6)) {
        pg8::Gemm g{512, 512, 512}; MergeOrder S{F.G, bx, (const char*)ZCb, (const char*)Yb, (const char*)WCAT};
        EpiMerge E{Gb, MCb, AB};
        pg8::gemm_phase(F.lds + RING_OFF, F.wave, g, S, E);
    }
    SEAM(6);
    if (IN(7)) {
        pg8::Gemm g{D, D, D}; pg8::GridOrder S{M / 256, D / 256, F.G, bx, (const char*)AB, (const char*)WOUT, (size_t)256 * D * 2, (size_t)256 * D * 2};
        EpiResid<true> E{H1B, H2B, (args.dupk == 7) ? SSD : SS2, 1.0f};
        pg8::gemm_phase(F.lds + RING_OFF, F.wave, g, S, E);
    }
    SEAM(7);
    if (IN(8)) {
        pg8::Gemm g{D, D, D}; pg8::GridOrder S{M / 256, 2 * DFF / 256, F.G, bx, (const char*)H2B, (const char*)W13B, (size_t)256 * D * 2, (size_t)256 * D * 2};
        EpiSwiglu E{HID, SS2};
        pg8::gemm_phase(F.lds + RING_OFF, F.wave, g, S, E);
    }
    SEAM(8);
    if (IN(9)) {
        pg8::Gemm g{DFF, DFF, DFF}; pg8::GridOrder S{M / 256, D / 256, F.G, bx, (const char*)HID, (const char*)W2B, (size_t)256 * DFF * 2, (size_t)256 * DFF * 2};
        const bool dup9 = args.dupk == 9;
        EpiFinal E{H2B, F.out, dup9 ? SSD : SS3, (unsigned*)(F.ctl + CW_FIN) + (dup9 ? 64 * 64 : 0), args.in[I_FINN], 0.5f};
        pg8::gemm_phase(F.lds + RING_OFF, F.wave, g, S, E);
    }
#undef IN
#undef SEAM
}

extern "C" void kernel_launch(void* const* d_in, const int* in_sizes, int n_in, void* d_out, int out_size, void* d_ws, size_t ws_size, hipStream_t stream) {
    static int grid = 0;
    if (grid == 0) {
        if (n_in != 30 || in_sizes[0] != M * D || out_size != M * D || ws_size < WS_END) { fprintf(stderr, "kernel_launch: unexpected problem shape (n_in %d, in0 %d, out %d, ws %zu); nothing launched\n", n_in, n_in > 0 ? in_sizes[0] : -1, out_size, ws_size); grid = -1; return; }
        int dev = 0, cus = 0, per_cu = 0;
        if (hipGetDevice(&dev) != hipSuccess || hipDeviceGetAttribute(&cus, hipDeviceAttributeMultiprocessorCount, dev) != hipSuccess) { grid = -1; return; }
        if (hipFuncSetAttribute((const void*)hyb_fwd, hipFuncAttributeMaxDynamicSharedMemorySize, LDS_BYTES) != hipSuccess) { fprintf(stderr, "kernel_launch: hipFuncSetAttribute failed\n"); grid = -1; return; }
        if (hipOccupancyMaxActiveBlocksPerMultiprocessor(&per_cu, (const void*)hyb_fwd, NWAVES * 64, LDS_BYTES) != hipSuccess || per_cu < 1)
            fprintf(stderr, "kernel_launch: note: occupancy query reports %d workgroups per CU\n", per_cu);
        (void)hipGetLastError();
        grid = cus;
    }
    if (grid < 0) return;
    if (hipMemsetAsync((char*)d_ws + WS_CTL, 0, CTL_ZERO_BYTES, stream) != hipSuccess) { fprintf(stderr, "kernel_launch: hipMemsetAsync failed\n"); return; }
    Args a{};
    for (int i = 0; i < 30; ++i) a.in[i] = (const float*)d_in[i];
    a.out = (float*)d_out; a.ws = (unsigned char*)d_ws;
    constexpr int NL = (DUPK >= 0) ? 2 : N_LAUNCHES;
    for (int li = 0; li < NL; ++li) {
        if (DUPK >= 0) { a.ph_lo = li == 0 ? 0 : DUPK; a.ph_hi = li == 0 ? DUPK + 1 : PER_PHASE; a.dupk = li == 0 ? DUPK : -1; }
        else { a.ph_lo = (N_LAUNCHES == PER_PHASE) ? li : 0; a.ph_hi = (N_LAUNCHES == PER_PHASE) ? li + 1 : PER_PHASE; a.dupk = -1; }
        a.li = li;
        hipLaunchKernelGGL(hyb_fwd, dim3(grid), dim3(NWAVES * 64), LDS_BYTES, stream, a);
        const hipError_t le = hipPeekAtLastError();
        if (le != hipSuccess) { fprintf(stderr, "kernel_launch: launch %d failed: %s\n", li, hipGetErrorName(le)); break; }
    }
}
```

Measured before the change: 871.1 us.

## Batch epilogue loads, add ticket-based side-job scheduling, parallelize SSM state pass, rework conv worker

Epilogues now issue all residual, gate and SSM-input loads for a half tile before computing, and normalisation factors are fetched in batches and computed with a hardware reciprocal square root. Side jobs after the GEMM phases (SSM prep, meta-token rows, weight repacking) are now handed out by an atomic ticket counter rather than static striding. The SSM inter-chunk state propagation is spread over all waves instead of one, and the convolution job becomes a persistent worker. The DUPK duplicate-phase timing scaffolding is removed. Together these aim to hide memory latency and balance load, at the cost of more registers and extra atomic and barrier traffic.

Measured after the change: 822.1 us. 1.06x faster.

```diff
diff --git a/kernel.hip b/kernel.hip
--- a/kernel.hip
+++ b/kernel.hip
@@ -4,9 +4,6 @@
 
 #ifndef MK_N_LAUNCHES
 #define MK_N_LAUNCHES 1
-#endif
-#ifndef DUPK
-#define DUPK -1
 #endif
 
 __device__ __forceinline__ int lane_id_opaque() { int l; asm volatile("v_mbcnt_lo_u32_b32 %0, -1, 0\n\tv_mbcnt_hi_u32_b32 %0, -1, %0" : "=v"(l)); return l; }
@@ -150,7 +147,6 @@
 constexpr size_t WS_SS0 = WS_SMALL + 32768;
 constexpr size_t WS_HIDM = WS_SMALL + 32768 + 4 * 65536;
 constexpr size_t WS_H1M = WS_HIDM + 16 * DFF * 4;
-constexpr size_t WS_SSD = WS_H1M + 16 * D * 4;
 constexpr size_t WS_W13A = 11 * MiB, WS_W2A = 22 * MiB, WS_WIN = 28 * MiB, WS_WCAT = 35 * MiB, WS_WOUT = 38 * MiB, WS_W13B = 40 * MiB, WS_W2B = 51 * MiB;
 constexpr size_t WS_AB = 57 * MiB;
 constexpr size_t WS_H1 = 89 * MiB;
@@ -162,7 +158,7 @@
 constexpr size_t WS_MC = WS_HID;
 constexpr size_t WS_S = WS_HID + 74 * MiB;
 constexpr size_t WS_END = 256 * MiB;
-static_assert(WS_SSD + 65536 <= WS_W13A, "small tables");
+static_assert(WS_H1M + 16 * D * 4 <= WS_W13A, "small tables");
 static_assert(WS_W2B + (size_t)D * DFF * 2 <= WS_AB && WS_AB + (size_t)M * D * 2 <= WS_H1 && WS_H1 + (size_t)M * D * 4 <= WS_HID, "ws map 1");
 static_assert(WS_Z + (size_t)(M + 16) * DCONV * 2 <= WS_UX && WS_UX + (size_t)NG * (NCH + 1) * UXK * 2 <= WS_ZC && WS_ZC + (size_t)M * DCONV * 2 <= WS_Y && WS_Y + (size_t)M * DSSM * 2 <= WS_S, "ws map 2");
 static_assert(WS_MC + (size_t)M * D * 2 <= WS_ZC, "MC overlay");
@@ -261,7 +257,7 @@
     __syncthreads();
 }
 
-struct Args { const float* in[30]; float* out; unsigned char* ws; int ph_lo, ph_hi, li, dupk; };
+struct Args { const float* in[30]; float* out; unsigned char* ws; int ph_lo, ph_hi, li, pad; };
 struct Frame {
     LAS unsigned char* lds; volatile LAS unsigned* MISC; gu32* ctl;
     int tid, lane, wave, vcu, G;
@@ -269,20 +265,34 @@
 };
 enum { I_X = 0, I_META, I_F1N, I_F1W1, I_F1W3, I_F1W2, I_MIXN, I_WIN, I_BGATE, I_DW, I_DWB, I_LNG, I_LNB, I_CPROJ, I_LRE, I_LIM, I_LDT, I_BRE, I_BIM, I_CRE, I_CIM, I_SD, I_WV, I_WG, I_WOUT, I_F2N, I_F2W1, I_F2W3, I_F2W2, I_FINN };
 
+constexpr int CW_TKT = 32768;
+__device__ __forceinline__ int wg_ticket(Frame& F, int k) {
+    __syncthreads();
+    if (F.tid == 0) F.MISC[16] = __hip_atomic_fetch_add((unsigned*)(F.ctl + CW_TKT + 64 * k), 1u, __ATOMIC_RELAXED, __HIP_MEMORY_SCOPE_AGENT);
+    __syncthreads();
+    return (int)F.MISC[16];
+}
 using pg8::Unit; using pg8::cvt_pk_bf16;
 __device__ __forceinline__ v4u pack8(const f32x4 a, const f32x4 b) { v4u w; w.x = cvt_pk_bf16(a[0], a[1]); w.y = cvt_pk_bf16(a[2], a[3]); w.z = cvt_pk_bf16(b[0], b[1]); w.w = cvt_pk_bf16(b[2], b[3]); return w; }
 __device__ __forceinline__ void unpack8(const v4u w, float (&o)[8]) { o[0] = bf2f(w.x & 0xffffu); o[1] = bf2f(w.x >> 16); o[2] = bf2f(w.y & 0xffffu); o[3] = bf2f(w.y >> 16); o[4] = bf2f(w.z & 0xffffu); o[5] = bf2f(w.z >> 16); o[6] = bf2f(w.w & 0xffffu); o[7] = bf2f(w.w >> 16); }
-__device__ __forceinline__ float rs_of(const float* SS, int row) { return 1.0f / sqrtf(SS[row] * (1.0f / D) + EPS); }
+__device__ __forceinline__ float rs_from(float ss) { return __builtin_amdgcn_rsqf(ss * (1.0f / D) + EPS); }
+__device__ __forceinline__ void load_rs8(const float* SS, int row0, float (&rs)[8]) {
+#pragma unroll
+    for (int i = 0; i < 8; ++i) rs[i] = SS[row0 + (i >> 2) * 128 + (i & 3) * 16];
+#pragma unroll
+    for (int i = 0; i < 8; ++i) rs[i] = rs_from(rs[i]);
+}
 
 struct EpiSwiglu {
     bf16* HID; const float* SS;
     __device__ __forceinline__ void operator()(const f32x4 (&acc)[2][2][4][2], const Unit& u, int wr, int wc) const {
         const int lane_ = lane_id_opaque(), fr = lane_ & 15, fq = lane_ >> 4;
         const int row0 = u.pm * 256 + wr * 64 + fr, col0 = u.pn * 128 + wc * 32 + 8 * fq;
+        float rsv[8]; load_rs8(SS, row0, rsv);
 #pragma unroll
         for (int ai = 0; ai < 2; ++ai)
 #pragma unroll
-            for (int m = 0; m < 4; ++m) { const int row = row0 + ai * 128 + m * 16; const float rs = rs_of(SS, row);
+            for (int m = 0; m < 4; ++m) { const int row = row0 + ai * 128 + m * 16; const float rs = rsv[ai * 4 + m];
                 f32x4 o0, o1;
 #pragma unroll
                 for (int j = 0; j < 4; ++j) { o0[j] = fsilu(acc[ai][0][m][0][j] * rs) * (acc[ai][1][m][0][j] * rs); o1[j] = fsilu(acc[ai][0][m][1][j] * rs) * (acc[ai][1][m][1][j] * rs); }
@@ -295,19 +305,26 @@
         const int lane_ = lane_id_opaque(), fr = lane_ & 15, fq = lane_ >> 4;
         const int row0 = u.pm * 256 + wr * 64 + fr, col0 = u.pn * 256 + wc * 32 + 8 * fq;
 #pragma unroll
-        for (int ai = 0; ai < 2; ++ai)
+        for (int ai = 0; ai < 2; ++ai) {
+            f32x4 r[4][2][2];
+#pragma unroll
+            for (int m = 0; m < 4; ++m)
+#pragma unroll
+                for (int bj = 0; bj < 2; ++bj) { const size_t off = (size_t)(row0 + ai * 128 + m * 16) * D + col0 + bj * 128;
+                    if (RBF16) { const v4u w = *(const v4u*)((const bf16*)R + off); r[m][bj][0] = __builtin_bit_cast(f32x4, w); }
+                    else { r[m][bj][0] = *(const f32x4*)((const float*)R + off); r[m][bj][1] = *(const f32x4*)((const float*)R + off + 4); } }
 #pragma unroll
             for (int m = 0; m < 4; ++m) { const int row = row0 + ai * 128 + m * 16; float ss = 0.f;
 #pragma unroll
                 for (int bj = 0; bj < 2; ++bj) { const size_t off = (size_t)row * D + col0 + bj * 128; f32x4 r0, r1;
-                    if (RBF16) { float t[8]; unpack8(*(const v4u*)((const bf16*)R + off), t); r0 = (f32x4){t[0], t[1], t[2], t[3]}; r1 = (f32x4){t[4], t[5], t[6], t[7]}; }
-                    else { r0 = *(const f32x4*)((const float*)R + off); r1 = *(const f32x4*)((const float*)R + off + 4); }
+                    if (RBF16) { float t[8]; unpack8(__builtin_bit_cast(v4u, r[m][bj][0]), t); r0 = (f32x4){t[0], t[1], t[2], t[3]}; r1 = (f32x4){t[4], t[5], t[6], t[7]}; }
+                    else { r0 = r[m][bj][0]; r1 = r[m][bj][1]; }
                     const f32x4 o0 = r0 + acc[ai][bj][m][0] * alpha, o1 = r1 + acc[ai][bj][m][1] * alpha;
                     *(v4u*)(OB + off) = pack8(o0, o1);
                     ss += (o0[0] * o0[0] + o0[1] * o0[1]) + (o0[2] * o0[2] + o0[3] * o0[3]) + (o1[0] * o1[0] + o1[1] * o1[1]) + (o1[2] * o1[2] + o1[3] * o1[3]); }
                 ss += __shfl_xor(ss, 16); ss += __shfl_xor(ss, 32);
-                if (fq == 0) atomicAdd(SS + row, ss);
-                asm volatile("" ::: "memory"); }
+                if (fq == 0) atomicAdd(SS + row, ss); }
+            asm volatile("" ::: "memory"); }
     }
 };
 struct EpiFinal {
@@ -316,35 +333,40 @@
         const int lane_ = lane_id_opaque(), fr = lane_ & 15, fq = lane_ >> 4;
         const int row0 = u.pm * 256 + wr * 64 + fr, col0 = u.pn * 256 + wc * 32 + 8 * fq;
 #pragma unroll
-        for (int ai = 0; ai < 2; ++ai)
+        for (int ai = 0; ai < 2; ++ai) {
+            v4u r[4][2];
+#pragma unroll
+            for (int m = 0; m < 4; ++m)
+#pragma unroll
+                for (int bj = 0; bj < 2; ++bj) r[m][bj] = *(const v4u*)(R + (size_t)(row0 + ai * 128 + m * 16) * D + col0 + bj * 128);
 #pragma unroll
             for (int m = 0; m < 4; ++m) { const int row = row0 + ai * 128 + m * 16; float ss = 0.f;
 #pragma unroll
-                for (int bj = 0; bj < 2; ++bj) { const size_t off = (size_t)row * D + col0 + bj * 128; float t[8]; unpack8(*(const v4u*)(R + off), t);
+                for (int bj = 0; bj < 2; ++bj) { float t[8]; unpack8(r[m][bj], t);
                     const f32x4 o0 = (f32x4){t[0], t[1], t[2], t[3]} + acc[ai][bj][m][0] * alpha, o1 = (f32x4){t[4], t[5], t[6], t[7]} + acc[ai][bj][m][1] * alpha;
                     acc[ai][bj][m][0] = o0; acc[ai][bj][m][1] = o1;
                     ss += (o0[0] * o0[0] + o0[1] * o0[1]) + (o0[2] * o0[2] + o0[3] * o0[3]) + (o1[0] * o1[0] + o1[1] * o1[1]) + (o1[2] * o1[2] + o1[3] * o1[3]); }
                 ss += __shfl_xor(ss, 16); ss += __shfl_xor(ss, 32);
-                if (fq == 0) atomicAdd(SS + row, ss);
-                asm volatile("" ::: "memory"); }
+                if (fq == 0) atomicAdd(SS + row, ss); }
+            asm volatile("" ::: "memory"); }
         asm volatile("s_waitcnt vmcnt(0)" ::: "memory");
         unsigned* cw = cnt + 64 * u.pm;
         if (lane_ == 0) __hip_atomic_fetch_add(cw, 1u, __ATOMIC_RELAXED, __HIP_MEMORY_SCOPE_AGENT);
+        f32x4 g[2][2];
+#pragma unroll
+        for (int bj = 0; bj < 2; ++bj) { g[bj][0] = *(const f32x4*)(gain + col0 + bj * 128); g[bj][1] = *(const f32x4*)(gain + col0 + bj * 128 + 4); }
         { unsigned sp = 0; while ((unsigned)__builtin_amdgcn_readfirstlane((int)__hip_atomic_load(cw, __ATOMIC_RELAXED, __HIP_MEMORY_SCOPE_AGENT)) < 32u) { __builtin_amdgcn_s_sleep(2); if (++sp > (1u << 20)) break; } }
-        f32x4 g[2][2];
-#pragma unroll
-        for (int bj = 0; bj < 2; ++bj) { g[bj][0] = *(const f32x4*)(gain + col0 + bj * 128); g[bj][1] = *(const f32x4*)(gain + col0 + bj * 128 + 4); }
+        float tot[8];
+#pragma unroll
+        for (int i = 0; i < 8; ++i) { tot[i] = 0.f; if (fq == 0) tot[i] = __hip_atomic_fetch_add(SS + row0 + (i >> 2) * 128 + (i & 3) * 16, 0.0f, __ATOMIC_RELAXED, __HIP_MEMORY_SCOPE_AGENT); }
 #pragma unroll
         for (int ai = 0; ai < 2; ++ai)
 #pragma unroll
             for (int m = 0; m < 4; ++m) { const int row = row0 + ai * 128 + m * 16;
-                float tot = 0.f; if (fq == 0) tot = __hip_atomic_fetch_add(SS + row, 0.0f, __ATOMIC_RELAXED, __HIP_MEMORY_SCOPE_AGENT);
-                tot = __shfl(tot, fr);
-                const float rs = 1.0f / sqrtf(tot * (1.0f / D) + EPS);
+                const float rs = rs_from(__shfl(tot[ai * 4 + m], fr));
 #pragma unroll
                 for (int bj = 0; bj < 2; ++bj) { const size_t off = (size_t)row * D + col0 + bj * 128;
-                    *(f32x4*)(OUT + off) = acc[ai][bj][m][0] * rs * g[bj][0]; *(f32x4*)(OUT + off + 4) = acc[ai][bj][m][1] * rs * g[bj][1]; }
-                asm volatile("" ::: "memory"); }
+                    *(f32x4*)(OUT + off) = acc[ai][bj][m][0] * rs * g[bj][0]; *(f32x4*)(OUT + off + 4) = acc[ai][bj][m][1] * rs * g[bj][1]; } }
     }
 };
 struct EpiMix {
@@ -357,7 +379,7 @@
 #pragma unroll
             for (int ai = 0; ai < 2; ++ai)
 #pragma unroll
-                for (int m = 0; m < 4; ++m) { const int row = row0 + ai * 128 + m * 16; const float rs = rs_of(SS, row); f32x4 o0, o1;
+                for (int m = 0; m < 4; ++m) { const int row = row0 + ai * 128 + m * 16; const float rs = rs_from(SS[row]); f32x4 o0, o1;
 #pragma unroll
                     for (int j = 0; j < 4; ++j) { o0[j] = (acc[ai][0][m][0][j] * rs) * fsigmoid(acc[ai][1][m][0][j] * rs); o1[j] = (acc[ai][0][m][1][j] * rs) * fsigmoid(acc[ai][1][m][1][j] * rs); }
                     *(v4u*)(Z + (size_t)row * DCONV + col0) = pack8(o0, o1); }
@@ -365,7 +387,7 @@
 #pragma unroll
             for (int ai = 0; ai < 2; ++ai)
 #pragma unroll
-                for (int m = 0; m < 4; ++m) { const int row = row0 + ai * 128 + m * 16; const float rs = rs_of(SS, row); const int ci = row >> 4, tt = row & 15;
+                for (int m = 0; m < 4; ++m) { const int row = row0 + ai * 128 + m * 16; const float rs = rs_from(SS[row]); const int ci = row >> 4, tt = row & 15;
 #pragma unroll
                     for (int bj = 0; bj < 2; ++bj) { const int c = (u.pn - 4) * 256 + bj * 128 + wc * 32 + 8 * fq, g = c >> 4, h0 = c & 15;
                         *(v4u*)(UX + ((size_t)(g * (NCH + 1) + ci) * UXK + tt * 16 + h0)) = pack8(acc[ai][bj][m][0] * rs, acc[ai][bj][m][1] * rs); } }
@@ -376,7 +398,7 @@
 #pragma unroll
                 for (int ai = 0; ai < 2; ++ai)
 #pragma unroll
-                    for (int m = 0; m < 4; ++m) { const int row = row0 + ai * 128 + m * 16; const float rs = rs_of(SS, row); f32x4 o0, o1;
+                    for (int m = 0; m < 4; ++m) { const int row = row0 + ai * 128 + m * 16; const float rs = rs_from(SS[row]); f32x4 o0, o1;
 #pragma unroll
                         for (int j = 0; j < 4; ++j) { o0[j] = fsigmoid(acc[ai][bj][m][0][j] * rs + b0[j]); o1[j] = fsigmoid(acc[ai][bj][m][1][j] * rs + b1[j]); }
                         *(v4u*)(G + (size_t)row * 2048 + c) = pack8(o0, o1); } }
@@ -390,17 +412,23 @@
         const int b = u.pm, g = u.pn, h0 = 8 * (fq & 1);
         const f32x4 d0 = *(const f32x4*)(dskip + g * 16 + h0), d1 = *(const f32x4*)(dskip + g * 16 + h0 + 4);
 #pragma unroll
-        for (int ai = 0; ai < 2; ++ai)
+        for (int ai = 0; ai < 2; ++ai) {
+            v4u uw[4][2];
+#pragma unroll
+            for (int m = 0; m < 4; ++m)
+#pragma unroll
+                for (int bj = 0; bj < 2; ++bj) { const int r = ai * 128 + wr * 64 + m * 16 + fr, tt = 8 * bj + 2 * wc + (fq >> 1);
+                    uw[m][bj] = *(const v4u*)(UX + ((size_t)(g * (NCH + 1) + b * 256 + r) * UXK + tt * 16 + h0)); }
 #pragma unroll
             for (int m = 0; m < 4; ++m) { const int r = ai * 128 + wr * 64 + m * 16 + fr;
 #pragma unroll
                 for (int bj = 0; bj < 2; ++bj) { const int tt = 8 * bj + 2 * wc + (fq >> 1);
-                    float uu[8]; unpack8(*(const v4u*)(UX + ((size_t)(g * (NCH + 1) + b * 256 + r) * UXK + tt * 16 + h0)), uu);
+                    float uu[8]; unpack8(uw[m][bj], uu);
                     f32x4 o0, o1;
 #pragma unroll
                     for (int j = 0; j < 4; ++j) { o0[j] = fgelu_tanh(acc[ai][bj][m][0][j] + d0[j] * uu[j]); o1[j] = fgelu_tanh(acc[ai][bj][m][1][j] + d1[j] * uu[4 + j]); }
-                    *(v4u*)(Y + ((size_t)(b * SEQ + r * 16 + tt) * DSSM + g * 16 + h0)) = pack8(o0, o1); }
-                asm volatile("" ::: "memory"); }
+                    *(v4u*)(Y + ((size_t)(b * SEQ + r * 16 + tt) * DSSM + g * 16 + h0)) = pack8(o0, o1); } }
+            asm volatile("" ::: "memory"); }
     }
 };
 struct EpiMerge {
@@ -410,25 +438,35 @@
         const int row0 = u.pm * 256 + wr * 64 + fr;
         if (u.kind == 0) {
 #pragma unroll
-            for (int ai = 0; ai < 2; ++ai)
+            for (int ai = 0; ai < 2; ++ai) {
+                v4u gw[4][2];
+#pragma unroll
+                for (int m = 0; m < 4; ++m)
+#pragma unroll
+                    for (int bj = 0; bj < 2; ++bj) gw[m][bj] = *(const v4u*)(G + (size_t)(row0 + ai * 128 + m * 16) * 2048 + u.pn * 256 + bj * 128 + wc * 32 + 8 * fq);
 #pragma unroll
                 for (int m = 0; m < 4; ++m) { const int row = row0 + ai * 128 + m * 16;
 #pragma unroll
                     for (int bj = 0; bj < 2; ++bj) { const int c = u.pn * 256 + bj * 128 + wc * 32 + 8 * fq;
-                        float gg[8]; unpack8(*(const v4u*)(G + (size_t)row * 2048 + c), gg); f32x4 o0, o1;
+                        float gg[8]; unpack8(gw[m][bj], gg); f32x4 o0, o1;
 #pragma unroll
                         for (int j = 0; j < 4; ++j) { o0[j] = gg[j] * acc[ai][bj][m][0][j]; o1[j] = gg[4 + j] * acc[ai][bj][m][1][j]; }
                         *(v4u*)(MC + (size_t)row * D + c) = pack8(o0, o1); } }
+                asm volatile("" ::: "memory"); }
         } else {
             const int c = u.pn * 256 + (u.kind - 1) * 128 + wc * 32 + 8 * fq;
 #pragma unroll
-            for (int ai = 0; ai < 2; ++ai)
+            for (int ai = 0; ai < 2; ++ai) {
+                v4u gw[4], mw[4];
+#pragma unroll
+                for (int m = 0; m < 4; ++m) { const int row = row0 + ai * 128 + m * 16; gw[m] = *(const v4u*)(G + (size_t)row * 2048 + D + c); mw[m] = *(const v4u*)(MC + (size_t)row * D + c); }
 #pragma unroll
                 for (int m = 0; m < 4; ++m) { const int row = row0 + ai * 128 + m * 16;
-                    float gg[8], mc[8]; unpack8(*(const v4u*)(G + (size_t)row * 2048 + D + c), gg); unpack8(*(const v4u*)(MC + (size_t)row * D + c), mc); f32x4 o0, o1;
+                    float gg[8], mc[8]; unpack8(gw[m], gg); unpack8(mw[m], mc); f32x4 o0, o1;
 #pragma unroll
                     for (int j = 0; j < 4; ++j) { o0[j] = mc[j] + gg[j] * (acc[ai][0][m][0][j] * fsigmoid(acc[ai][1][m][0][j])); o1[j] = mc[4 + j] + gg[4 + j] * (acc[ai][0][m][1][j] * fsigmoid(acc[ai][1][m][1][j])); }
                     *(v4u*)(MG + (size_t)row * D + c) = pack8(o0, o1); }
+                asm volatile("" ::: "memory"); }
         }
     }
 };
@@ -597,57 +635,79 @@
 #pragma unroll
         for (int nt = 0; nt < 8; ++nt) *(LAS f32x4*)(smeta + 16 * nt + 4 * fq) = accm[nt]; }
     __syncthreads();
-    if (w == 0) { const f32x2 lc = ((const f32x2*)(F.ws + WS_LAMC))[g * 64 + lane]; f32x2 x = *(const LAS f32x2*)(smeta + 2 * lane);
-        unsigned* xp = (unsigned*)(UX + (size_t)(g * (NCH + 1) + b * 256) * UXK + 256) + lane;
+    { const f32x2 lc = ((const f32x2*)(F.ws + WS_LAMC))[g * 64 + lane];
+      LAS f32x2* Ew = (LAS f32x2*)(F.lds + SMETA_OFF + 512);
+      f32x2 l = (f32x2){0.f, 0.f};
 #pragma unroll 8
-        for (int ci = 0; ci < 256; ++ci) { xp[(size_t)ci * (UXK / 2)] = cvt_pk_bf16(x.x, x.y); const f32x2 s = Sl[ci * 64 + lane]; const float nx = lc.x * x.x - lc.y * x.y + s.x, ny = lc.x * x.y + lc.y * x.x + s.y; x.x = nx; x.y = ny; }
-        VM_WAIT(); }
-    __syncthreads();
-}
-
-__device__ __forceinline__ void conv_job(Frame& F, const Args& args, int jt) {
+      for (int k = 0; k < 32; ++k) { LAS f32x2* sp = Sl + (32 * w + k) * 64 + lane; const f32x2 sv = *sp; *sp = l; const float nx = lc.x * l.x - lc.y * l.y + sv.x, ny = lc.x * l.y + lc.y * l.x + sv.y; l.x = nx; l.y = ny; }
+      Ew[w * 64 + lane] = l;
+      f32x2 l32 = lc;
+#pragma unroll
+      for (int q = 0; q < 5; ++q) { const float nx = l32.x * l32.x - l32.y * l32.y, ny = 2.f * l32.x * l32.y; l32.x = nx; l32.y = ny; }
+      __syncthreads();
+      f32x2 X = *(const LAS f32x2*)(smeta + 2 * lane);
+      for (int v = 0; v < w; ++v) { const f32x2 e = Ew[v * 64 + lane]; const float nx = l32.x * X.x - l32.y * X.y + e.x, ny = l32.x * X.y + l32.y * X.x + e.y; X.x = nx; X.y = ny; }
+      unsigned* xp = (unsigned*)(UX + (size_t)(g * (NCH + 1) + b * 256 + 32 * w) * UXK + 256) + lane;
+      f32x2 pw = X;
+#pragma unroll 8
+      for (int k = 0; k < 32; ++k) { const f32x2 lv = Sl[(32 * w + k) * 64 + lane]; xp[(size_t)k * (UXK / 2)] = cvt_pk_bf16(pw.x + lv.x, pw.y + lv.y); const float nx = lc.x * pw.x - lc.y * pw.y, ny = lc.x * pw.y + lc.y * pw.x; pw.x = nx; pw.y = ny; }
+      VM_WAIT(); }
+    __syncthreads();
+}
+
+__device__ __forceinline__ void conv_worker(Frame& F, const Args& args, int wi) {
     LAS unsigned char* zs = F.lds + RING_OFF;
-    LAS float* cs = (LAS float*)(F.lds + RING_OFF + 62 * 1024);
+    LAS float* cs = (LAS float*)(F.lds + RING_OFF + 65536);
     const bf16* Z = (const bf16*)(F.ws + WS_Z); bf16* ZC = (bf16*)(F.ws + WS_ZC);
-    const int tid = F.tid, row0 = 32 * jt, b = row0 / SEQ, t0 = row0 % SEQ;
+    const int tid = F.tid, lane = F.lane, w = F.wave, b = wi >> 5, T0 = (wi & 31) * 128;
+    auto zrow = [&](int ti, int cb) -> v4u { v4u v = (v4u){0u, 0u, 0u, 0u};
+        if (ti >= 0) v = *(const v4u*)((const char*)Z + (size_t)(b * SEQ + ti) * 1024 + cb); else if (ti >= -NMETA) v = *(const v4u*)((const char*)Z + (size_t)(M + NMETA + ti) * 1024 + cb); return v; };
     { v4u v[8];
 #pragma unroll
-      for (int it = 0; it < 8; ++it) { const int i = tid + 512 * it, ri = i >> 6, cb = (i & 63) * 16, ti = t0 - 30 + ri; v[it] = (v4u){0u, 0u, 0u, 0u};
-          if (i < 62 * 64) { if (ti >= 0) v[it] = *(const v4u*)((const char*)Z + (size_t)(b * SEQ + ti) * 1024 + cb); else if (ti >= -NMETA) v[it] = *(const v4u*)((const char*)Z + (size_t)(M + NMETA + ti) * 1024 + cb); } }
-#pragma unroll
-      for (int it = 0; it < 8; ++it) { const int i = tid + 512 * it; if (i < 62 * 64) *(LAS v4u*)(zs + (i >> 6) * 1024 + (i & 63) * 16) = v[it]; } }
+      for (int it = 0; it < 8; ++it) { const int q = tid + 512 * it; v[it] = (v4u){0u, 0u, 0u, 0u}; if (q < 62 * 64) v[it] = zrow(T0 - 30 + (q >> 6), (q & 63) * 16); }
+#pragma unroll
+      for (int it = 0; it < 8; ++it) { const int q = tid + 512 * it; if (q < 62 * 64) *(LAS v4u*)(zs + (((q >> 6) + 2) & 63) * 1024 + (q & 63) * 16) = v[it]; } }
     const int cp = tid & 255, th = tid >> 8;
     const float* dw = args.in[I_DW]; f32x2 wgt[CWID];
 #pragma unroll
     for (int k = 0; k < CWID; ++k) wgt[k] = *(const f32x2*)(dw + k * DCONV + 2 * cp);
     const f32x2 bias = *(const f32x2*)(args.in[I_DWB] + 2 * cp);
-    __syncthreads();
+    const f32x4 g0 = *(const f32x4*)(args.in[I_LNG] + 4 * lane), g1 = *(const f32x4*)(args.in[I_LNG] + 256 + 4 * lane), b0 = *(const f32x4*)(args.in[I_LNB] + 4 * lane), b1 = *(const f32x4*)(args.in[I_LNB] + 256 + 4 * lane);
 #pragma unroll 1
-    for (int hf = 0; hf < 2; ++hf) {
-        f32x2 acc[8];
-#pragma unroll
-        for (int t = 0; t < 8; ++t) acc[t] = bias;
-        const LAS unsigned char* zb = zs + (16 * th + 8 * hf) * 1024 + 4 * cp;
-#pragma unroll
-        for (int i = 0; i < 38; ++i) { const unsigned zz = *(const LAS unsigned*)(zb + i * 1024); const float z0 = bf2f(zz & 0xffffu), z1 = bf2f(zz >> 16);
-#pragma unroll
-            for (int t = 0; t < 8; ++t) { const int k = i - t; if (k >= 0 && k < CWID) { acc[t].x += wgt[k].x * z0; acc[t].y += wgt[k].y * z1; } } }
-#pragma unroll
-        for (int t = 0; t < 8; ++t) *(LAS f32x2*)(cs + (16 * th + 8 * hf + t) * 512 + 2 * cp) = acc[t];
-    }
-    __syncthreads();
-    const int lane = F.lane, w = F.wave;
-    const f32x4 g0 = *(const f32x4*)(args.in[I_LNG] + 4 * lane), g1 = *(const f32x4*)(args.in[I_LNG] + 256 + 4 * lane), b0 = *(const f32x4*)(args.in[I_LNB] + 4 * lane), b1 = *(const f32x4*)(args.in[I_LNB] + 256 + 4 * lane);
-#pragma unroll
-    for (int q = 0; q < 4; ++q) { const int t = 4 * w + q; const f32x4 x0 = *(const LAS f32x4*)(cs + t * 512 + 4 * lane), x1 = *(const LAS f32x4*)(cs + t * 512 + 256 + 4 * lane);
-        const float mu = wave_sum((x0[0] + x0[1]) + (x0[2] + x0[3]) + (x1[0] + x1[1]) + (x1[2] + x1[3])) * (1.f / DCONV);
-        const f32x4 d0 = x0 - mu, d1 = x1 - mu;
-        const float var = wave_sum((d0[0] * d0[0] + d0[1] * d0[1]) + (d0[2] * d0[2] + d0[3] * d0[3]) + (d1[0] * d1[0] + d1[1] * d1[1]) + (d1[2] * d1[2] + d1[3] * d1[3])) * (1.f / DCONV);
-        const float rstd = 1.0f / sqrtf(var + EPS); f32x4 o0 = d0 * rstd * g0 + b0, o1 = d1 * rstd * g1 + b1;
-#pragma unroll
-        for (int j = 0; j < 4; ++j) { o0[j] = fsilu(o0[j]); o1[j] = fsilu(o1[j]); }
-        bf16* zr = ZC + (size_t)(row0 + t) * DCONV;
-        *(v2u*)(zr + 4 * lane) = (v2u){cvt_pk_bf16(o0[0], o0[1]), cvt_pk_bf16(o0[2], o0[3])}; *(v2u*)(zr + 256 + 4 * lane) = (v2u){cvt_pk_bf16(o1[0], o1[1]), cvt_pk_bf16(o1[2], o1[3])}; }
+    for (int j = 0; j < 4; ++j) {
+        __syncthreads();
+#pragma unroll 1
+        for (int hf = 0; hf < 2; ++hf) {
+            f32x2 acc[8];
+#pragma unroll
+            for (int t = 0; t < 8; ++t) acc[t] = bias;
+            const int base = 32 * j + 16 * th + 8 * hf + 2;
+#pragma unroll
+            for (int i = 0; i < 38; ++i) { const unsigned zz = *(const LAS unsigned*)(zs + (((base + i) & 63) << 10) + 4 * cp); const float z0 = bf2f(zz & 0xffffu), z1 = bf2f(zz >> 16);
+#pragma unroll
+                for (int t = 0; t < 8; ++t) { const int k = i - t; if (k >= 0 && k < CWID) { acc[t].x += wgt[k].x * z0; acc[t].y += wgt[k].y * z1; } } }
+#pragma unroll
+            for (int t = 0; t < 8; ++t) *(LAS f32x2*)(cs + (16 * th + 8 * hf + t) * 512 + 2 * cp) = acc[t];
+        }
+        __syncthreads();
+        v4u nx[4];
+        if (j < 3) {
+#pragma unroll
+            for (int it = 0; it < 4; ++it) { const int q = tid + 512 * it; nx[it] = zrow(T0 + 32 * j + 32 + (q >> 6), (q & 63) * 16); } }
+#pragma unroll
+        for (int q = 0; q < 4; ++q) { const int t = 4 * w + q; const f32x4 x0 = *(const LAS f32x4*)(cs + t * 512 + 4 * lane), x1 = *(const LAS f32x4*)(cs + t * 512 + 256 + 4 * lane);
+            const float mu = wave_sum((x0[0] + x0[1]) + (x0[2] + x0[3]) + (x1[0] + x1[1]) + (x1[2] + x1[3])) * (1.f / DCONV);
+            const f32x4 d0 = x0 - mu, d1 = x1 - mu;
+            const float var = wave_sum((d0[0] * d0[0] + d0[1] * d0[1]) + (d0[2] * d0[2] + d0[3] * d0[3]) + (d1[0] * d1[0] + d1[1] * d1[1]) + (d1[2] * d1[2] + d1[3] * d1[3])) * (1.f / DCONV);
+            const float rstd = __builtin_amdgcn_rsqf(var + EPS); f32x4 o0 = d0 * rstd * g0 + b0, o1 = d1 * rstd * g1 + b1;
+#pragma unroll
+            for (int jj = 0; jj < 4; ++jj) { o0[jj] = fsilu(o0[jj]); o1[jj] = fsilu(o1[jj]); }
+            bf16* zr = ZC + (size_t)(b * SEQ + T0 + 32 * j + t) * DCONV;
+            *(v2u*)(zr + 4 * lane) = (v2u){cvt_pk_bf16(o0[0], o0[1]), cvt_pk_bf16(o0[2], o0[3])}; *(v2u*)(zr + 256 + 4 * lane) = (v2u){cvt_pk_bf16(o1[0], o1[1]), cvt_pk_bf16(o1[2], o1[3])}; }
+        if (j < 3) {
+#pragma unroll
+            for (int it = 0; it < 4; ++it) { const int q = tid + 512 * it; *(LAS v4u*)(zs + ((32 * j + 64 + (q >> 6)) & 63) * 1024 + (q & 63) * 16) = nx[it]; } }
+    }
     __syncthreads();
 }
 
@@ -675,7 +735,7 @@
     bf16* AB = (bf16*)(ws + WS_AB); bf16* H1B = (bf16*)(ws + WS_H1); bf16* H2B = (bf16*)(ws + WS_H1 + 32 * MiB); bf16* HID = (bf16*)(ws + WS_HID);
     bf16* Zb = (bf16*)(ws + WS_Z); bf16* UXb = (bf16*)(ws + WS_UX); bf16* ZCb = (bf16*)(ws + WS_ZC); bf16* Yb = (bf16*)(ws + WS_Y); bf16* MCb = (bf16*)(ws + WS_MC);
     float* SS0 = (float*)(ws + WS_SS0); float* SS1 = SS0 + M; float* SS2 = SS1 + M; float* SS3 = SS2 + M;
-    float* HIDM = (float*)(ws + WS_HIDM); float* H1M = (float*)(ws + WS_H1M); float* SSD = (float*)(ws + WS_SSD);
+    float* HIDM = (float*)(ws + WS_HIDM); float* H1M = (float*)(ws + WS_H1M);
     bf16* Gb = (bf16*)F.out;
     const int bx = (int)blockIdx.x;
     const int gw = F.vcu * NWAVES + F.wave, NGW = F.G * NWAVES;
@@ -699,19 +759,20 @@
         pg8::Gemm g{D, D, D}; pg8::GridOrder S{M / 256, 2 * DFF / 256, F.G, bx, (const char*)AB, (const char*)W13A, (size_t)256 * D * 2, (size_t)256 * D * 2};
         EpiSwiglu E{HID, SS0};
         pg8::gemm_phase(F.lds + RING_OFF, F.wave, g, S, E);
-        if (lb >= 0) {
-            F.lane = lane_id_opaque(); F.tid = F.wave * 64 + F.lane;
-            if (lb < NG) ssm_prep_job(F, args, lb);
-            for (int j = lb - NG; j >= 0 && j < DFF / 16; j += F.G - F.G / 2 - NG) { float* hm = HIDM; const int c0 = 16 * j; const bf16* b0 = W13A + (size_t)glu_row(c0) * D;
-                meta_job<2, true>(F, args.in[I_META], D, b0, b0 + (size_t)128 * D, [=](int r, int jj, float a, float b) { hm[r * DFF + c0 + jj] = fsilu(a) * b; }); }
+        F.lane = lane_id_opaque(); F.tid = F.wave * 64 + F.lane;
+        for (;;) { const int t = wg_ticket(F, 0);
+            if (t < NG) { ssm_prep_job(F, args, t); continue; }
+            if (t < NG + DFF / 16) { float* hm = HIDM; const int c0 = 16 * (t - NG); const bf16* b0 = W13A + (size_t)glu_row(c0) * D;
+                meta_job<2, true>(F, args.in[I_META], D, b0, b0 + (size_t)128 * D, [=](int r, int jj, float a, float b) { hm[r * DFF + c0 + jj] = fsilu(a) * b; }); continue; }
+            const int tj = t - (NG + DFF / 16); if (tj >= (T_WIN - T_W13A) / 16) break;
             LAS float* scr = (LAS float*)(F.lds + RING_OFF + F.wave * 16384);
-            for (int it = T_W13A + lgw; it < T_WIN; it += NLGW) weight_item(args, ws, scr, it, F.lane);
+            weight_item(args, ws, scr, T_W13A + 16 * tj + F.wave, F.lane); weight_item(args, ws, scr, T_W13A + 16 * tj + 8 + F.wave, F.lane);
         }
     }
     SEAM(1);
     if (IN(2)) {
         pg8::Gemm g{DFF, DFF, DFF}; pg8::GridOrder S{M / 256, D / 256, F.G, bx, (const char*)HID, (const char*)W2A, (size_t)256 * DFF * 2, (size_t)256 * DFF * 2};
-        EpiResid<true> E{AB, H1B, (args.dupk == 2) ? SSD : SS1, 0.5f};
+        EpiResid<true> E{AB, H1B, SS1, 0.5f};
         pg8::gemm_phase(F.lds + RING_OFF, F.wave, g, S, E);
         F.lane = lane_id_opaque(); F.tid = F.wave * 64 + F.lane;
         for (int j = bx; j < D / 16; j += F.G) { float* hm = H1M; const float* mt = args.in[I_META]; const int c0 = 16 * j;
@@ -722,16 +783,15 @@
         pg8::Gemm g{D, D, D}; pg8::GridOrder S{M / 256, DIN / 256, F.G, bx, (const char*)H1B, (const char*)WIN, (size_t)256 * D * 2, (size_t)256 * D * 2};
         EpiMix E{SS1, Zb, UXb, Gb, args.in[I_BGATE]};
         pg8::gemm_phase(F.lds + RING_OFF, F.wave, g, S, E);
-        if (lb >= 0) {
-            F.lane = lane_id_opaque(); F.tid = F.wave * 64 + F.lane;
-            for (int j = lb; j < 64; j += F.G - F.G / 2) {
-                if (j < 32) { bf16* zz = Zb; const int c0 = 16 * j; const bf16* b0 = WIN + (size_t)glu_row(c0) * D;
-                    meta_job<2, true>(F, H1M, D, b0, b0 + (size_t)128 * D, [=](int r, int jj, float a, float b) { zz[(size_t)(M + r) * DCONV + c0 + jj] = (bf16)f2bf(a * fsigmoid(b)); });
-                } else { bf16* ux = UXb; const int gg = j - 32;
-                    meta_job<1, true>(F, H1M, D, WIN + (size_t)(1024 + 16 * gg) * D, nullptr, [=](int r, int jj, float a, float) { ux[(size_t)(gg * (NCH + 1) + NCH) * UXK + r * 16 + jj] = (bf16)f2bf(a); }); }
-            }
+        F.lane = lane_id_opaque(); F.tid = F.wave * 64 + F.lane;
+        for (;;) { const int j = wg_ticket(F, 1);
+            if (j < 32) { bf16* zz = Zb; const int c0 = 16 * j; const bf16* b0 = WIN + (size_t)glu_row(c0) * D;
+                meta_job<2, true>(F, H1M, D, b0, b0 + (size_t)128 * D, [=](int r, int jj, float a, float b) { zz[(size_t)(M + r) * DCONV + c0 + jj] = (bf16)f2bf(a * fsigmoid(b)); }); continue; }
+            if (j < 64) { bf16* ux = UXb; const int gg = j - 32;
+                meta_job<1, true>(F, H1M, D, WIN + (size_t)(1024 + 16 * gg) * D, nullptr, [=](int r, int jj, float a, float) { ux[(size_t)(gg * (NCH + 1) + NCH) * UXK + r * 16 + jj] = (bf16)f2bf(a); }); continue; }
+            const int tj = j - 64; if (tj >= (T_W2B - T_WIN) / 16) break;
             LAS float* scr = (LAS float*)(F.lds + RING_OFF + F.wave * 16384);
-            for (int it = T_WIN + lgw; it < T_W2B; it += NLGW) weight_item(args, ws, scr, it, F.lane);
+            weight_item(args, ws, scr, T_WIN + 16 * tj + F.wave, F.lane); weight_item(args, ws, scr, T_WIN + 16 * tj + 8 + F.wave, F.lane);
         }
     }
     SEAM(3);
@@ -741,11 +801,8 @@
             pg8::Gemm g{UXK, UXK, UXK}; SsmOrder S{1 << 20, bx, (const char*)UXb, (const char*)(ws + WS_BS2)};
             EpiSsmY E{UXb, args.in[I_SD], Yb};
             pg8::gemm_phase(F.lds + RING_OFF, F.wave, g, S, E);
-            F.lane = lane_id_opaque(); F.tid = F.wave * 64 + F.lane;
-            conv_job(F, args, bx);
-        } else {
-            for (int j = bx; j < 512; j += F.G - BATCH * NG) conv_job(F, args, j);
         }
+        else conv_worker(F, args, bx - BATCH * NG);
     }
     SEAM(4);
     if (IN(6)) {
@@ -756,7 +813,7 @@
     SEAM(6);
     if (IN(7)) {
         pg8::Gemm g{D, D, D}; pg8::GridOrder S{M / 256, D / 256, F.G, bx, (const char*)AB, (const char*)WOUT, (size_t)256 * D * 2, (size_t)256 * D * 2};
-        EpiResid<true> E{H1B, H2B, (args.dupk == 7) ? SSD : SS2, 1.0f};
+        EpiResid<true> E{H1B, H2B, SS2, 1.0f};
         pg8::gemm_phase(F.lds + RING_OFF, F.wave, g, S, E);
     }
     SEAM(7);
@@ -768,8 +825,7 @@
     SEAM(8);
     if (IN(9)) {
         pg8::Gemm g{DFF, DFF, DFF}; pg8::GridOrder S{M / 256, D / 256, F.G, bx, (const char*)HID, (const char*)W2B, (size_t)256 * DFF * 2, (size_t)256 * DFF * 2};
-        const bool dup9 = args.dupk == 9;
-        EpiFinal E{H2B, F.out, dup9 ? SSD : SS3, (unsigned*)(F.ctl + CW_FIN) + (dup9 ? 64 * 64 : 0), args.in[I_FINN], 0.5f};
+        EpiFinal E{H2B, F.out, SS3, (unsigned*)(F.ctl + CW_FIN), args.in[I_FINN], 0.5f};
         pg8::gemm_phase(F.lds + RING_OFF, F.wave, g, S, E);
     }
 #undef IN
@@ -793,11 +849,8 @@
     Args a{};
     for (int i = 0; i < 30; ++i) a.in[i] = (const float*)d_in[i];
     a.out = (float*)d_out; a.ws = (unsigned char*)d_ws;
-    constexpr int NL = (DUPK >= 0) ? 2 : N_LAUNCHES;
-    for (int li = 0; li < NL; ++li) {
-        if (DUPK >= 0) { a.ph_lo = li == 0 ? 0 : DUPK; a.ph_hi = li == 0 ? DUPK + 1 : PER_PHASE; a.dupk = li == 0 ? DUPK : -1; }
-        else { a.ph_lo = (N_LAUNCHES == PER_PHASE) ? li : 0; a.ph_hi = (N_LAUNCHES == PER_PHASE) ? li + 1 : PER_PHASE; a.dupk = -1; }
-        a.li = li;
+    for (int li = 0; li < N_LAUNCHES; ++li) {
+        a.ph_lo = (N_LAUNCHES == PER_PHASE) ? li : 0; a.ph_hi = (N_LAUNCHES == PER_PHASE) ? li + 1 : PER_PHASE; a.li = li;
         hipLaunchKernelGGL(hyb_fwd, dim3(grid), dim3(NWAVES * 64), LDS_BYTES, stream, a);
         const hipError_t le = hipPeekAtLastError();
         if (le != hipSuccess) { fprintf(stderr, "kernel_launch: launch %d failed: %s\n", li, hipGetErrorName(le)); break; }
```
